# Kernel optimization log

Hardware: AMD Instinct MI355X
Metric: run time of the kernel (lower is better)

## Reference

```python
"""One inference step of a 4-layer hybrid decoder trunk (YOCO-style dual path).

Layers 0..DEPTH//2-1 : Mamba-2 SSD mixers (grouped B/C heads, causal depthwise conv on x/B/C,
                       chunked state-space-duality scan, SiLU-gated grouped RMSNorm).
Layers DEPTH//2..    : dilated sliding-window attention (LongNet mixture of dilations) whose
                       K/V is computed ONCE from the residual after the last SSD layer and shared.
Every layer: pre-RMSNorm -> mixer -> residual add -> Gemma-3n style per-layer input embedding
(sigmoid-gated projection of p[i]) added to the residual.

Inputs:
  x_prompt (BATCH, SEQ, D_MODEL), x_sample (DEC_BATCH, DEC_SEQ, D_MODEL)
  state_ssm  (DEPTH//2, DEC_BATCH, SSM_HEADS, SSM_HEADDIM, D_STATE)   SSD recurrent state
  state_conv (DEPTH//2, DEC_BATCH, CONV_K-1, CONV_DIM)                last conv input rows
  cache_kv_g{1,2,3} (DEC_BATCH, min(W_g, PAST_LEN), 2, ATT_KV_HEADS, ATT_HEAD_DIM)
                    shared window K/V buffers (k post QK-norm + rotary, v), W_g = 128, 512, 2048
  p_prompt (DEPTH, BATCH, SEQ, 256), p_sample (DEPTH, DEC_BATCH, DEC_SEQ, 256)
  weights (see setup_inputs)
Output tuple:
  (y_prompt (BATCH, SEQ, D_MODEL),
   y_sample (DEC_BATCH, DEC_SEQ, D_MODEL),
   ssm_prompt  (DEPTH//2, BATCH, SSM_HEADS, SSM_HEADDIM, D_STATE),
   conv_prompt (DEPTH//2, BATCH, CONV_K-1, CONV_DIM),
   ssm_sample  (DEPTH//2, DEC_BATCH, SSM_HEADS, SSM_HEADDIM, D_STATE),
   conv_sample (DEPTH//2, DEC_BATCH, CONV_K-1, CONV_DIM),
   kv_prompt_g1/g2/g3 (BATCH, min(W_g, SEQ), 2, ATT_KV_HEADS, ATT_HEAD_DIM)  window buffers left by the prompt,
   kv_sample_g1/g2/g3 (DEC_BATCH, DEC_SEQ, 2, ATT_KV_HEADS, ATT_HEAD_DIM)    new K/V rows of the sample tokens)
"""
import math
import jax, jax.numpy as jnp
from jax import lax

D_MODEL = 1024
BATCH = 2
SEQ = 8192
DEPTH = 4
DEC_BATCH = 32
DEC_SEQ = 8
PAST_LEN = 8192

N_A_LAYERS = DEPTH // 2
N_B_LAYERS = DEPTH - N_A_LAYERS
EXPAND = 2
D_INNER = EXPAND * D_MODEL
SSM_HEADDIM = 64
SSM_HEADS = D_INNER // SSM_HEADDIM
SSM_GROUPS = 4
D_STATE = 128
CONV_K = 4
CONV_DIM = D_INNER + 2 * SSM_GROUPS * D_STATE
SSD_CHUNK = 128
M_IN_DIM = D_INNER + CONV_DIM + SSM_HEADS
ATT_HEAD_DIM = 64
ATT_HEADS = D_MODEL // ATT_HEAD_DIM
ATT_KV_HEADS = 4
ATT_REP = ATT_HEADS // ATT_KV_HEADS
DILATION_GROUPS = ((128, 1), (512, 4), (2048, 16))
N_DGROUPS = len(DILATION_GROUPS)
ATT_WIDTH = ATT_HEADS * ATT_HEAD_DIM
KV_DIM = 2 * N_DGROUPS * ATT_KV_HEADS * ATT_HEAD_DIM
Q_BLOCK = 128
ROPE_THETA = 10000.0
PLE_DIM = 256
EPS = 1e-6


def rms_norm(x, w):
    xf = x.astype(jnp.float32)
    y = xf * lax.rsqrt(jnp.mean(xf * xf, axis=-1, keepdims=True) + EPS)
    return (y * w.astype(jnp.float32)).astype(x.dtype)


def rope(x, pos):
    half = x.shape[-1] // 2
    inv = 1.0 / (ROPE_THETA ** (jnp.arange(half, dtype=jnp.float32) / half))
    ang = pos.astype(jnp.float32)[:, None] * inv[None, :]
    ang = ang.reshape((ang.shape[0],) + (1,) * (x.ndim - 3) + (half,))
    cos, sin = jnp.cos(ang), jnp.sin(ang)
    xf = x.astype(jnp.float32)
    x1, x2 = xf[..., :half], xf[..., half:]
    return jnp.concatenate([x1 * cos - x2 * sin, x2 * cos + x1 * sin], axis=-1).astype(x.dtype)


def ssd(x, dt, A, B, C, h0, chunk):
    b, L, nh, p = x.shape
    g, n = B.shape[2], B.shape[3]
    r = nh // g
    c = L // chunk
    f32 = jnp.float32
    x = x.astype(f32).reshape(b, c, chunk, g, r, p)
    dt = dt.astype(f32).reshape(b, c, chunk, g, r)
    B = B.astype(f32).reshape(b, c, chunk, g, n)
    C = C.astype(f32).reshape(b, c, chunk, g, n)
    acum = jnp.cumsum(dt * A.reshape(g, r), axis=2)
    causal = jnp.tril(jnp.ones((chunk, chunk), dtype=bool))
    seg = acum[:, :, :, None] - acum[:, :, None, :]
    decay_ls = jnp.exp(jnp.where(causal[None, None, :, :, None, None], seg, -jnp.inf))
    xdt = x * dt[..., None]
    cb = jnp.einsum('bclgn,bcsgn->bclsg', C, B)
    y_diag = jnp.einsum('bclsgr,bcsgrp->bclgrp', cb[..., None] * decay_ls, xdt)
    decay_end = jnp.exp(acum[:, :, -1:] - acum)
    states = jnp.einsum('bcsgn,bcsgrp->bcgrpn', B, xdt * decay_end[..., None])
    chunk_decay = jnp.exp(acum[:, :, -1])

    def step(h, inp):
        dec, st = inp
        return h * dec[..., None, None] + st, h

    h_final, h_in = lax.scan(step, h0.astype(f32).reshape(b, g, r, p, n),
                             (jnp.moveaxis(chunk_decay, 1, 0), jnp.moveaxis(states, 1, 0)))
    y_off = jnp.einsum('bclgn,cbgrpn->bclgrp', C, h_in) * jnp.exp(acum)[..., None]
    y = (y_diag + y_off).reshape(b, L, nh, p)
    return y, h_final.reshape(b, nh, p, n)


def mamba_mixer(u, conv_state, ssm_state, in_w, conv_w, conv_b, dt_bias, A_log, d_skip, norm_w, out_w):
    b, L, _ = u.shape
    proj = u @ in_w
    z = proj[..., :D_INNER]
    xbc = proj[..., D_INNER:D_INNER + CONV_DIM]
    dt_raw = proj[..., D_INNER + CONV_DIM:]
    xpad = jnp.concatenate([conv_state.astype(xbc.dtype), xbc], axis=1)
    new_conv = xpad[:, xpad.shape[1] - (CONV_K - 1):]
    acc = conv_b + xpad[:, 0:L] * conv_w[0]
    for k in range(1, CONV_K):
        acc = acc + xpad[:, k:k + L] * conv_w[k]
    xbc = jax.nn.silu(acc)
    xs = xbc[..., :D_INNER]
    Bm = xbc[..., D_INNER:D_INNER + SSM_GROUPS * D_STATE].reshape(b, L, SSM_GROUPS, D_STATE)
    Cm = xbc[..., D_INNER + SSM_GROUPS * D_STATE:].reshape(b, L, SSM_GROUPS, D_STATE)
    dt = jax.nn.softplus((dt_raw + dt_bias).astype(jnp.float32))
    A = -jnp.exp(A_log.astype(jnp.float32))
    xh = xs.reshape(b, L, SSM_HEADS, SSM_HEADDIM)
    y, h = ssd(xh, dt, A, Bm, Cm, ssm_state, math.gcd(L, SSD_CHUNK))
    y = y + xh.astype(jnp.float32) * d_skip.astype(jnp.float32)[:, None]
    y = y.reshape(b, L, D_INNER) * jax.nn.silu(z.astype(jnp.float32))
    yg = y.reshape(b, L, SSM_GROUPS, D_INNER // SSM_GROUPS)
    yg = yg * lax.rsqrt(jnp.mean(yg * yg, axis=-1, keepdims=True) + EPS)
    y = yg.reshape(b, L, D_INNER) * norm_w.astype(jnp.float32)
    return y.astype(u.dtype) @ out_w, new_conv, h.astype(ssm_state.dtype)


def shared_kv(h, pos, kv_norm_w, kv_w, k_norm_w):
    b, L, _ = h.shape
    kv = (rms_norm(h, kv_norm_w) @ kv_w).reshape(b, L, 2, N_DGROUPS, ATT_KV_HEADS, ATT_HEAD_DIM)
    k = rope(rms_norm(kv[:, :, 0], k_norm_w), pos)
    return k, kv[:, :, 1]


def dilated_attend(q, kv_groups, rows_groups):
    b, Lq = q.shape[:2]
    outs, lses = [], []
    for gi in range(N_DGROUPS):
        window, dil = DILATION_GROUPS[gi]
        k, v = kv_groups[gi]
        n_keys = window // dil + 1
        idx = rows_groups[gi][:, None] - dil * jnp.arange(n_keys, dtype=jnp.int32)[None, :]
        valid = idx >= 0
        idx = jnp.maximum(idx, 0)
        kg = jnp.take(k, idx, axis=1)
        vg = jnp.take(v, idx, axis=1)
        qg = q[:, :, gi].reshape(b, Lq, ATT_KV_HEADS, ATT_REP, ATT_HEAD_DIM)
        s = jnp.einsum('bqkrd,bqjkd->bqkrj', qg, kg).astype(jnp.float32)
        s = jnp.where(valid[None, :, None, None, :], s, -jnp.inf)
        lse = jax.nn.logsumexp(s, axis=-1)
        pr = jnp.exp(s - lse[..., None])
        o = jnp.einsum('bqkrj,bqjkd->bqkrd', pr.astype(vg.dtype), vg)
        outs.append(o.astype(jnp.float32))
        lses.append(lse)
    wts = jax.nn.softmax(jnp.stack(lses, axis=0), axis=0)
    o = jnp.sum(jnp.stack(outs, axis=0) * wts[..., None], axis=0)
    return o.reshape(b, Lq, ATT_HEADS, ATT_HEAD_DIM)


def prompt_attend(q, k, v):
    b, L = q.shape[:2]
    nb = L // Q_BLOCK
    kvs = [(k[:, :, g], v[:, :, g]) for g in range(N_DGROUPS)]
    qb = jnp.moveaxis(q.reshape((b, nb, Q_BLOCK) + q.shape[2:]), 1, 0)
    starts = jnp.arange(nb, dtype=jnp.int32) * Q_BLOCK

    def blk(args):
        qi, st = args
        rows = st + jnp.arange(Q_BLOCK, dtype=jnp.int32)
        return dilated_attend(qi, kvs, [rows] * N_DGROUPS)

    o = lax.map(blk, (qb, starts))
    return jnp.moveaxis(o, 0, 1).reshape(b, L, ATT_HEADS, ATT_HEAD_DIM)


def attn_mixer(u, pos, attend, in_w, q_norm_w, out_w):
    b, L, _ = u.shape
    proj = u @ in_w
    q = proj[..., :N_DGROUPS * ATT_WIDTH].reshape(b, L, N_DGROUPS, ATT_HEADS, ATT_HEAD_DIM)
    gate = proj[..., N_DGROUPS * ATT_WIDTH:]
    q = rope(rms_norm(q, q_norm_w), pos) * (ATT_HEAD_DIM ** -0.5)
    o = attend(q)
    y = o.reshape(b, L, ATT_WIDTH) * jax.nn.silu(gate.astype(jnp.float32))
    return y.astype(u.dtype) @ out_w


def ple_add(h, p_i, ple_w_i, gate_w_i, ple_norm_i):
    gate = jax.nn.sigmoid((rms_norm(h, ple_norm_i) @ gate_w_i).astype(jnp.float32))
    return h + (gate * (p_i @ ple_w_i).astype(jnp.float32)).astype(h.dtype)


def trunk(x, p, pos, conv_states, ssm_states, make_attend, W):
    h = x
    new_conv, new_ssm = [], []
    k_sh, v_sh, attend = None, None, None
    for i in range(DEPTH):
        if i < N_A_LAYERS:
            u = rms_norm(h, W['norm_w'][i])
            out, c_new, s_new = mamba_mixer(u, conv_states[i], ssm_states[i], W['m_in_w'][i], W['m_conv_w'][i],
                                            W['m_conv_b'][i], W['m_dt_bias'][i], W['m_A_log'][i], W['m_D'][i],
                                            W['m_norm_w'][i], W['m_out_w'][i])
            new_conv.append(c_new)
            new_ssm.append(s_new)
        else:
            if i == N_A_LAYERS:
                k_sh, v_sh = shared_kv(h, pos, W['kv_norm_w'], W['kv_w'], W['k_norm_w'])
                attend = make_attend(k_sh, v_sh)
            j = i - N_A_LAYERS
            u = rms_norm(h, W['norm_w'][i])
            out = attn_mixer(u, pos, attend, W['a_in_w'][j], W['a_q_norm_w'][j], W['a_out_w'][j])
        h = h + out
        h = ple_add(h, p[i], W['ple_w'][i], W['ple_gate_w'][i], W['ple_norm_w'][i])
    return h, jnp.stack(new_conv, axis=0), jnp.stack(new_ssm, axis=0), k_sh, v_sh


def setup_inputs(seed: int = 0) -> dict:
    key = jax.random.key(seed)
    ks = jax.random.split(key, 32)
    f32 = jnp.float32

    def nrm(k, shape):
        return jax.random.normal(k, shape, f32)

    dt0 = jnp.exp(jax.random.uniform(ks[0], (N_A_LAYERS, SSM_HEADS), f32) * (math.log(0.1) - math.log(0.001)) + math.log(0.001))
    dt_bias = dt0 + jnp.log(-jnp.expm1(-dt0))
    A_log = jnp.log(jax.random.uniform(ks[1], (N_A_LAYERS, SSM_HEADS), f32, 1.0, 16.0))
    win_len = [min(w, PAST_LEN) for (w, _) in DILATION_GROUPS]
    return {
        'x_prompt': nrm(ks[2], (BATCH, SEQ, D_MODEL)),
        'x_sample': nrm(ks[3], (DEC_BATCH, DEC_SEQ, D_MODEL)),
        'state_ssm': 0.1 * nrm(ks[4], (N_A_LAYERS, DEC_BATCH, SSM_HEADS, SSM_HEADDIM, D_STATE)),
        'state_conv': nrm(ks[5], (N_A_LAYERS, DEC_BATCH, CONV_K - 1, CONV_DIM)),
        'cache_kv_g1': nrm(ks[6], (DEC_BATCH, win_len[0], 2, ATT_KV_HEADS, ATT_HEAD_DIM)),
        'cache_kv_g2': nrm(ks[7], (DEC_BATCH, win_len[1], 2, ATT_KV_HEADS, ATT_HEAD_DIM)),
        'cache_kv_g3': nrm(ks[8], (DEC_BATCH, win_len[2], 2, ATT_KV_HEADS, ATT_HEAD_DIM)),
        'p_prompt': nrm(ks[9], (DEPTH, BATCH, SEQ, PLE_DIM)),
        'p_sample': nrm(ks[10], (DEPTH, DEC_BATCH, DEC_SEQ, PLE_DIM)),
        'norm_w': 1.0 + 0.02 * nrm(ks[11], (DEPTH, D_MODEL)),
        'm_in_w': nrm(ks[12], (N_A_LAYERS, D_MODEL, M_IN_DIM)) * D_MODEL ** -0.5,
        'm_conv_w': nrm(ks[13], (N_A_LAYERS, CONV_K, CONV_DIM)) * CONV_K ** -0.5,
        'm_conv_b': 0.02 * nrm(ks[14], (N_A_LAYERS, CONV_DIM)),
        'm_dt_bias': dt_bias,
        'm_A_log': A_log,
        'm_D': 1.0 + 0.02 * nrm(ks[15], (N_A_LAYERS, SSM_HEADS)),
        'm_norm_w': 1.0 + 0.02 * nrm(ks[16], (N_A_LAYERS, D_INNER)),
        'm_out_w': nrm(ks[17], (N_A_LAYERS, D_INNER, D_MODEL)) * D_INNER ** -0.5,
        'kv_norm_w': 1.0 + 0.02 * nrm(ks[18], (D_MODEL,)),
        'kv_w': nrm(ks[19], (D_MODEL, KV_DIM)) * D_MODEL ** -0.5,
        'k_norm_w': 1.0 + 0.02 * nrm(ks[20], (ATT_HEAD_DIM,)),
        'a_in_w': nrm(ks[21], (N_B_LAYERS, D_MODEL, (N_DGROUPS + 1) * ATT_WIDTH)) * D_MODEL ** -0.5,
        'a_q_norm_w': 1.0 + 0.02 * nrm(ks[22], (N_B_LAYERS, ATT_HEAD_DIM)),
        'a_out_w': nrm(ks[23], (N_B_LAYERS, ATT_WIDTH, D_MODEL)) * ATT_WIDTH ** -0.5,
        'ple_w': nrm(ks[24], (DEPTH, PLE_DIM, D_MODEL)) * PLE_DIM ** -0.5,
        'ple_gate_w': nrm(ks[25], (DEPTH, D_MODEL, D_MODEL)) * D_MODEL ** -0.5,
        'ple_norm_w': 1.0 + 0.02 * nrm(ks[26], (DEPTH, D_MODEL)),
    }


def reference(x_prompt, x_sample, state_ssm, state_conv, cache_kv_g1, cache_kv_g2, cache_kv_g3,
              p_prompt, p_sample, norm_w, m_in_w, m_conv_w, m_conv_b, m_dt_bias, m_A_log, m_D,
              m_norm_w, m_out_w, kv_norm_w, kv_w, k_norm_w, a_in_w, a_q_norm_w, a_out_w,
              ple_w, ple_gate_w, ple_norm_w):
    W = {'norm_w': norm_w, 'm_in_w': m_in_w, 'm_conv_w': m_conv_w, 'm_conv_b': m_conv_b,
         'm_dt_bias': m_dt_bias, 'm_A_log': m_A_log, 'm_D': m_D, 'm_norm_w': m_norm_w,
         'm_out_w': m_out_w, 'kv_norm_w': kv_norm_w, 'kv_w': kv_w, 'k_norm_w': k_norm_w,
         'a_in_w': a_in_w, 'a_q_norm_w': a_q_norm_w, 'a_out_w': a_out_w, 'ple_w': ple_w,
         'ple_gate_w': ple_gate_w, 'ple_norm_w': ple_norm_w}

    b_p, seq = x_prompt.shape[0], x_prompt.shape[1]
    pos_p = jnp.arange(seq, dtype=jnp.int32)
    conv0 = jnp.zeros((N_A_LAYERS, b_p, CONV_K - 1, CONV_DIM), x_prompt.dtype)
    ssm0 = jnp.zeros((N_A_LAYERS, b_p, SSM_HEADS, SSM_HEADDIM, D_STATE), x_prompt.dtype)
    y_prompt, conv_p, ssm_p, k_p, v_p = trunk(x_prompt, p_prompt, pos_p, conv0, ssm0,
                                              lambda k, v: (lambda q: prompt_attend(q, k, v)), W)
    lw = [min(w, seq) for (w, _) in DILATION_GROUPS]
    kv_p1 = jnp.stack([k_p[:, seq - lw[0]:, 0], v_p[:, seq - lw[0]:, 0]], axis=2)
    kv_p2 = jnp.stack([k_p[:, seq - lw[1]:, 1], v_p[:, seq - lw[1]:, 1]], axis=2)
    kv_p3 = jnp.stack([k_p[:, seq - lw[2]:, 2], v_p[:, seq - lw[2]:, 2]], axis=2)

    dec_seq = x_sample.shape[1]
    pos_s = PAST_LEN + jnp.arange(dec_seq, dtype=jnp.int32)
    caches = (cache_kv_g1, cache_kv_g2, cache_kv_g3)

    def sample_make_attend(k, v):
        kvs = [(jnp.concatenate([caches[g][:, :, 0].astype(k.dtype), k[:, :, g]], axis=1),
                jnp.concatenate([caches[g][:, :, 1].astype(v.dtype), v[:, :, g]], axis=1))
               for g in range(N_DGROUPS)]
        rows = [caches[g].shape[1] + jnp.arange(dec_seq, dtype=jnp.int32) for g in range(N_DGROUPS)]
        return lambda q: dilated_attend(q, kvs, rows)

    y_sample, conv_s, ssm_s, k_s, v_s = trunk(x_sample, p_sample, pos_s, state_conv, state_ssm,
                                              sample_make_attend, W)
    kv_s1 = jnp.stack([k_s[:, :, 0], v_s[:, :, 0]], axis=2)
    kv_s2 = jnp.stack([k_s[:, :, 1], v_s[:, :, 1]], axis=2)
    kv_s3 = jnp.stack([k_s[:, :, 2], v_s[:, :, 2]], axis=2)
    return (y_prompt, y_sample, ssm_p, conv_p, ssm_s, conv_s, kv_p1, kv_p2, kv_p3, kv_s1, kv_s2, kv_s3)
```

## Files before the change

### kernel.hip

```cpp
#include <hip/hip_runtime.h>
#include <cstdio>
#include <cstdint>

#define LAS __attribute__((address_space(3)))
#define RLX_AGENT __ATOMIC_RELAXED, __HIP_MEMORY_SCOPE_AGENT
typedef unsigned short bf16;
typedef float f32x4 __attribute__((ext_vector_type(4)));
typedef float f32x2 __attribute__((ext_vector_type(2)));
typedef unsigned u32x4 __attribute__((ext_vector_type(4)));
typedef unsigned u32x2 __attribute__((ext_vector_type(2)));
typedef short bf16x8 __attribute__((ext_vector_type(8)));
typedef __bf16 bf16x2_t __attribute__((ext_vector_type(2)));

__device__ __forceinline__ unsigned pk2(float lo, float hi) { f32x2 v = {lo, hi}; bf16x2_t b = __builtin_convertvector(v, bf16x2_t); return __builtin_bit_cast(unsigned, b); }
__device__ __forceinline__ float bflo(unsigned u) { return __uint_as_float(u << 16); }
__device__ __forceinline__ float bfhi(unsigned u) { return __uint_as_float(u & 0xffff0000u); }
__device__ __forceinline__ float bf1(bf16 h) { return __uint_as_float(((unsigned)h) << 16); }
__device__ __forceinline__ void unpack8(const u32x4 v, float* f) { f[0] = bflo(v.x); f[1] = bfhi(v.x); f[2] = bflo(v.y); f[3] = bfhi(v.y); f[4] = bflo(v.z); f[5] = bfhi(v.z); f[6] = bflo(v.w); f[7] = bfhi(v.w); }
__device__ __forceinline__ u32x4 pack8(const float* f) { u32x4 v; v.x = pk2(f[0], f[1]); v.y = pk2(f[2], f[3]); v.z = pk2(f[4], f[5]); v.w = pk2(f[6], f[7]); return v; }
__device__ __forceinline__ float silu_f(float x) { return x / (1.f + __expf(-x)); }
__device__ __forceinline__ float sigmoid_f(float x) { return 1.f / (1.f + __expf(-x)); }
__device__ __forceinline__ float softplus_f(float x) { return x > 20.f ? x : log1pf(__expf(x)); }
__device__ __forceinline__ float wave_sum(float v) {
#pragma unroll
    for (int o = 1; o < 64; o <<= 1) v += __shfl_xor(v, o);
    return v;
}
__device__ __forceinline__ float wave_max(float v) {
#pragma unroll
    for (int o = 1; o < 64; o <<= 1) v = fmaxf(v, __shfl_xor(v, o));
    return v;
}

#define XB_TMO      128
#define XB_XCNT(j)  (256  + 64 * (j))
#define XB_XSUB(j)  (1280 + 64 * (j))
#define XB_XGEN(j)  (2304 + 64 * (j))
#define XB_TOP      3328
#define XB_TOPGEN   3392
#define XCD_BAR_WORDS 3456
#define XB_SPIN_CAP (1u << 18)

__device__ __forceinline__ unsigned xb_ld(unsigned* p)              { return __hip_atomic_load(p, __ATOMIC_RELAXED, __HIP_MEMORY_SCOPE_AGENT); }
__device__ __forceinline__ unsigned xb_add(unsigned* p, unsigned v) { return __hip_atomic_fetch_add(p, v, __ATOMIC_RELAXED, __HIP_MEMORY_SCOPE_AGENT); }
__device__ __forceinline__ unsigned xb_xcc_id() { return (unsigned)__builtin_amdgcn_s_getreg((3 << 11) | 20) & 0xFu; }
#define XB_SPIN(cond, bar) do { unsigned _sp = 0; while (cond) { __builtin_amdgcn_s_sleep(1); \
    if ((++_sp & 255u) == 0u) { if (xb_ld(&(bar)[XB_TMO])) break; if (_sp > XB_SPIN_CAP) { atomicAdd(&(bar)[XB_TMO], 1u); break; } } } } while (0)

struct XcdBarrier { unsigned* bar; unsigned x; volatile LAS unsigned* st; };

__device__ __forceinline__ XcdBarrier xcd_barrier_post(unsigned* bar, volatile LAS unsigned* st) {
    XcdBarrier b; b.bar = bar; b.x = xb_xcc_id(); b.st = st;
    if (threadIdx.x == 0) (void)xb_add(&bar[XB_XCNT(b.x)], 1u);
    return b;
}
__device__ __forceinline__ void xcd_barrier_complete(unsigned* bar, unsigned x, unsigned& nloc, unsigned& nx) {
    const unsigned G = gridDim.x * gridDim.y * gridDim.z;
    unsigned sum, cnt, mine, sp = 0u;
    for (;;) {
        sum = 0u; cnt = 0u; mine = 0u;
#pragma unroll
        for (unsigned j = 0; j < 16; ++j) { const unsigned c = xb_ld(&bar[XB_XCNT(j)]); sum += c; cnt += (c > 0u) ? 1u : 0u; mine = (j == x) ? c : mine; }
        if (sum == G) break;
        __builtin_amdgcn_s_sleep(1);
        if ((++sp & 255u) == 0u) { if (xb_ld(&bar[XB_TMO])) break; if (sp > XB_SPIN_CAP) { atomicAdd(&bar[XB_TMO], 1u); break; } }
    }
    nloc = mine > 0u ? mine : 1u; nx = cnt > 0u ? cnt : 1u;
}
__device__ __forceinline__ void xcd_barrier(const XcdBarrier& b) {
    asm volatile("s_waitcnt vmcnt(0)" ::: "memory");
    __syncthreads();
    if (threadIdx.x == 0) {
        unsigned* bar = b.bar;
        __builtin_amdgcn_s_waitcnt(0);
        unsigned nloc = b.st[0], nx = b.st[1];
        if (nloc == 0u) { xcd_barrier_complete(bar, b.x, nloc, nx); b.st[0] = nloc; b.st[1] = nx; }
        const unsigned old = xb_add(&bar[XB_XSUB(b.x)], 1u);
        const unsigned gen = old / nloc;
        if (old + 1u == (gen + 1u) * nloc) {
            __builtin_amdgcn_fence(__ATOMIC_RELEASE, "agent");
            asm volatile("s_waitcnt vmcnt(0)" ::: "memory");
            const unsigned og = xb_add(&bar[XB_TOP], 1u);
            const unsigned tg = og / nx;
            if (og + 1u == (tg + 1u) * nx) xb_add(&bar[XB_TOPGEN], 1u);
            else XB_SPIN(xb_ld(&bar[XB_TOPGEN]) == tg, bar);
            __builtin_amdgcn_fence(__ATOMIC_ACQUIRE, "agent");
            xb_add(&bar[XB_XGEN(b.x)], 1u);
            asm volatile("s_waitcnt vmcnt(0)" ::: "memory");
        } else {
            XB_SPIN(xb_ld(&bar[XB_XGEN(b.x)]) == gen, bar);
            __builtin_amdgcn_fence(__ATOMIC_ACQUIRE, "agent");
            asm volatile("s_waitcnt vmcnt(0)" ::: "memory");
        }
    }
    __syncthreads();
}
namespace pg8 {
#define PG8_LAS __attribute__((address_space(3)))
typedef unsigned short bf16_t;
typedef short bf16x8 __attribute__((ext_vector_type(8)));
typedef float f32x4 __attribute__((ext_vector_type(4)));
typedef unsigned u32x4 __attribute__((ext_vector_type(4)));
constexpr int BM = 256, BK = 64, HALF = 128, HTB = HALF * BK * 2  , STAGE_BYTES = 8 * HTB, NXCD = 8, WGM = 8;

__host__ __device__ __forceinline__ int lds_byte(int r, int c) { const int st = (r >> 4) * 2 + (c >> 5), rr = r & 15, cc = c & 31, ob = rr * 64 + cc * 2; return st * 1024 + (ob ^ (((ob >> 9) & 1) << 5)); }
__host__ __device__ __forceinline__ void stage_rc(int b, int& R, int& C) { const int st = b / 1024, sb = b % 1024, swz = sb ^ (((sb >> 9) & 1) << 5); R = (st >> 1) * 16 + swz / 64; C = (st & 1) * 32 + (swz % 64) / 2; }
__host__ __device__ __forceinline__ int perm32(int rho) { const int n = rho >> 4, i = rho & 15; return 8 * (i >> 2) + 4 * n + (i & 3); }

struct Unit { int pm, pn; };
struct Gemm { const bf16_t* A; const bf16_t* Bt; int M, N, K; };

struct StaticOrder {
    int nM, nN, nwg, G, c;
    __host__ __device__ void init(int M, int N, int G_, int c_) { nM = M / BM; nN = N / BM; nwg = nM * nN; G = G_; c = c_; }
    __host__ __device__ bool next(int i, Unit& u) const {
        const long L = (long)i * G + c; if (L >= nwg) return false;
        int wgid = (int)L; { const int q = nwg / NXCD, r = nwg % NXCD, xcd = wgid % NXCD, off = wgid / NXCD; wgid = (xcd < r ? xcd * (q + 1) : r * (q + 1) + (xcd - r) * q) + off; }
        const int nig = WGM * nN, gid = wgid / nig, fm = gid * WGM, gsz = (nM - fm) < WGM ? (nM - fm) : WGM;
        u.pm = fm + ((wgid % nig) % gsz); u.pn = (wgid % nig) / gsz; return true;
    }
    __device__ __forceinline__ void a_ready(const Unit&) const {}
    __device__ __forceinline__ void done(const Unit&) const {}
};

template <class Epi, class Sched, bool ALIGN_EPI = false, bool SP2 = false>
__device__ __forceinline__ void gemm_phase(PG8_LAS unsigned char* lds, const Gemm g, const Sched& S, const Epi& E) {
    int tid_l = threadIdx.x; asm volatile("" : "+v"(tid_l));
    const int tid = tid_l, wid = __builtin_amdgcn_readfirstlane(tid >> 6), lane = tid & 63, wr = wid >> 2, wc = wid & 3, fr = lane & 15, fq = lane >> 4;
    const int K = g.K, nt = K / BK;
    unsigned voffA[2], voffB[2];
#pragma unroll
    for (int i = 0; i < 2; ++i) { int R, C; stage_rc(tid * 16 + i * 8192, R, C); const int Rb = Epi::PERM ? ((R & ~31) + perm32(R & 31)) : R;
        voffA[i] = (unsigned)(R * K + C) * 2u; voffB[i] = (unsigned)(Rb * K + C) * 2u; }
    const size_t kstep = (size_t)(BK * 2);
    const size_t hstep = (size_t)HALF * K * 2;
    const size_t tstep = 2 * hstep;
    const unsigned ldsw = (unsigned)wid * 1024u;
    const int aoff = lds_byte(wr * 64 + fr, fq * 8), boff = lds_byte(wc * 32 + fr, fq * 8);
#define PG8_SA(b, h) (((b) * 2 + (h)) * HTB)
#define PG8_SB(b, h) ((4 + (b) * 2 + (h)) * HTB)
#define PG8_STAGE(bufoff, gbase, voff) do { _Pragma("unroll") for (int _i = 0; _i < 2; ++_i) \
        __builtin_amdgcn_global_load_lds((const unsigned*)((const char*)(gbase) + (voff)[_i]), (PG8_LAS unsigned*)(lds + (bufoff) + ldsw + _i * 8192), 16, 0, 0); } while (0)
#define PG8_LDA(dst, b, h) do { _Pragma("unroll") for (int m = 0; m < 4; ++m) _Pragma("unroll") for (int k = 0; k < 2; ++k) dst[m][k] = *(const PG8_LAS bf16x8*)(lds + PG8_SA(b, h) + aoff + m * 2048 + k * 1024); } while (0)
#define PG8_LDB(dst, b, h) do { _Pragma("unroll") for (int n = 0; n < 2; ++n) _Pragma("unroll") for (int k = 0; k < 2; ++k) dst[n][k] = *(const PG8_LAS bf16x8*)(lds + PG8_SB(b, h) + boff + n * 2048 + k * 1024); } while (0)
#define PG8_MMA(ai, bj, At, Bt) do { __builtin_amdgcn_s_setprio(1); _Pragma("unroll") for (int m = 0; m < 4; ++m) _Pragma("unroll") for (int n = 0; n < 2; ++n) _Pragma("unroll") for (int k = 0; k < 2; ++k) \
        acc[ai][bj][m][n] = __builtin_amdgcn_mfma_f32_16x16x32_bf16(Bt[n][k], At[m][k], acc[ai][bj][m][n], 0, 0, 0); __builtin_amdgcn_s_setprio(0); } while (0)
#define PG8_WAIT_V(n) asm volatile("s_waitcnt vmcnt(" #n ")" ::: "memory")
#define PG8_WAIT_L(n) asm volatile("s_waitcnt lgkmcnt(" #n ")" ::: "memory")
#define PG8_BAR __builtin_amdgcn_s_barrier()
#define PG8_SCHED __builtin_amdgcn_sched_barrier(0)
    Unit cur, nxt; int ui = 0;
    if (!S.next(0, cur)) return;
    f32x4 acc[2][2][4][2];
#pragma unroll
    for (int a = 0; a < 2; ++a)
#pragma unroll
        for (int b = 0; b < 2; ++b)
#pragma unroll
            for (int m = 0; m < 4; ++m)
#pragma unroll
                for (int n = 0; n < 2; ++n) acc[a][b][m][n] = (f32x4){0.f, 0.f, 0.f, 0.f};
    bf16x8 At[4][2], B0[2][2], B1[2][2];
    const char* cA = (const char*)g.A + (size_t)cur.pm * tstep; const char* cB = (const char*)g.Bt + (size_t)cur.pn * tstep;
    S.a_ready(cur);
    if constexpr (SP2) {
        PG8_STAGE(PG8_SB(0, 0), cB, voffB); PG8_STAGE(PG8_SB(0, 1), cB + hstep, voffB); PG8_STAGE(PG8_SA(0, 0), cA, voffA); PG8_STAGE(PG8_SA(0, 1), cA + hstep, voffA);
        if (wr == 1) PG8_BAR;
        PG8_WAIT_V(2); PG8_BAR;
        PG8_STAGE(PG8_SB(1, 0), cB + kstep, voffB); PG8_STAGE(PG8_SA(1, 0), cA + kstep, voffA); PG8_STAGE(PG8_SB(1, 1), cB + hstep + kstep, voffB);
        PG8_WAIT_V(6); PG8_BAR;
    } else {
        PG8_STAGE(PG8_SB(0, 0), cB, voffB); PG8_STAGE(PG8_SA(0, 0), cA, voffA); PG8_STAGE(PG8_SB(0, 1), cB + hstep, voffB); PG8_STAGE(PG8_SA(0, 1), cA + hstep, voffA);
        if (wr == 1) PG8_BAR;
        PG8_WAIT_V(4); PG8_BAR;
        PG8_STAGE(PG8_SB(1, 0), cB + kstep, voffB); PG8_STAGE(PG8_SA(1, 0), cA + kstep, voffA); PG8_STAGE(PG8_SB(1, 1), cB + hstep + kstep, voffB);
        PG8_WAIT_V(6); PG8_BAR;
    }
    for (;;) {
        const bool has_next = S.next(ui + 1, nxt);
        const char* nA = has_next ? (const char*)g.A + (size_t)nxt.pm * tstep : cA; const char* nB = has_next ? (const char*)g.Bt + (size_t)nxt.pn * tstep : cB;
        for (int t = 0; t < nt; t += 2) {
            const bool last = (t == nt - 2);
            const char* a1 = cA + (size_t)(t + 1) * kstep;
            const char* a2 = last ? nA : cA + (size_t)(t + 2) * kstep; const char* b2 = last ? nB : cB + (size_t)(t + 2) * kstep;
            const char* a3 = a2 + kstep; const char* b3 = b2 + kstep;
            if (last && has_next) S.a_ready(nxt);
            if constexpr (SP2) {
            PG8_LDB(B0, 0, 0); PG8_LDB(B1, 0, 1); PG8_SCHED; PG8_LDA(At, 0, 0); PG8_STAGE(PG8_SA(1, 1), a1 + hstep, voffA);
            PG8_WAIT_V(8); PG8_WAIT_L(0); PG8_BAR; PG8_MMA(0, 0, At, B0); PG8_MMA(0, 1, At, B1); PG8_BAR; PG8_SCHED;
            PG8_LDA(At, 0, 1); PG8_STAGE(PG8_SB(0, 0), b2, voffB); PG8_STAGE(PG8_SB(0, 1), b2 + hstep, voffB); PG8_STAGE(PG8_SA(0, 0), a2, voffA);
            PG8_WAIT_V(8); PG8_WAIT_L(0); PG8_BAR; PG8_MMA(1, 0, At, B0); PG8_MMA(1, 1, At, B1); PG8_BAR; PG8_SCHED;
            PG8_LDB(B0, 1, 0); PG8_LDB(B1, 1, 1); PG8_SCHED; PG8_LDA(At, 1, 0); PG8_STAGE(PG8_SA(0, 1), a2 + hstep, voffA);
            PG8_WAIT_V(8); PG8_WAIT_L(0); PG8_BAR; PG8_MMA(0, 0, At, B0); PG8_MMA(0, 1, At, B1); PG8_BAR; PG8_SCHED;
            PG8_LDA(At, 1, 1); PG8_STAGE(PG8_SB(1, 0), b3, voffB); PG8_STAGE(PG8_SB(1, 1), b3 + hstep, voffB); PG8_STAGE(PG8_SA(1, 0), a3, voffA);
            PG8_WAIT_V(8); PG8_WAIT_L(0); PG8_BAR; PG8_MMA(1, 0, At, B0); PG8_MMA(1, 1, At, B1); PG8_BAR; PG8_SCHED;
            } else {
            PG8_LDB(B0, 0, 0); PG8_SCHED; PG8_LDA(At, 0, 0); PG8_STAGE(PG8_SA(1, 1), a1 + hstep, voffA);
            PG8_WAIT_L(8); PG8_BAR; PG8_WAIT_L(0); PG8_MMA(0, 0, At, B0); PG8_BAR; PG8_SCHED;
            PG8_LDB(B1, 0, 1); PG8_STAGE(PG8_SB(0, 0), b2, voffB);
            PG8_BAR; PG8_WAIT_L(0); PG8_MMA(0, 1, At, B1); PG8_BAR;
            PG8_LDA(At, 0, 1); PG8_STAGE(PG8_SA(0, 0), a2, voffA);
            PG8_BAR; PG8_WAIT_L(0); PG8_MMA(1, 0, At, B0); PG8_BAR; PG8_SCHED;
            PG8_STAGE(PG8_SB(0, 1), b2 + hstep, voffB);
            PG8_WAIT_V(6); PG8_BAR; PG8_MMA(1, 1, At, B1); PG8_BAR;
            PG8_LDB(B0, 1, 0); PG8_SCHED; PG8_LDA(At, 1, 0); PG8_STAGE(PG8_SA(0, 1), a2 + hstep, voffA);
            PG8_WAIT_L(8); PG8_BAR; PG8_WAIT_L(0); PG8_MMA(0, 0, At, B0); PG8_BAR; PG8_SCHED;
            PG8_LDB(B1, 1, 1); PG8_STAGE(PG8_SB(1, 0), b3, voffB);
            PG8_BAR; PG8_WAIT_L(0); PG8_MMA(0, 1, At, B1); PG8_BAR;
            PG8_LDA(At, 1, 1); PG8_STAGE(PG8_SA(1, 0), a3, voffA);
            PG8_BAR; PG8_WAIT_L(0); PG8_MMA(1, 0, At, B0); PG8_BAR; PG8_SCHED;
            PG8_STAGE(PG8_SB(1, 1), b3 + hstep, voffB);
            PG8_WAIT_V(6); PG8_BAR; PG8_MMA(1, 1, At, B1); PG8_BAR;
            }
        }
        if constexpr (ALIGN_EPI) { if (wr == 0) PG8_BAR; }
        if constexpr (!Epi::AFTER_DRAIN) { E(acc, cur, wr, wc, fr, fq); S.done(cur); }
        if (!has_next) break;
#pragma unroll
        for (int a = 0; a < 2; ++a)
#pragma unroll
            for (int b = 0; b < 2; ++b)
#pragma unroll
                for (int m = 0; m < 4; ++m)
#pragma unroll
                    for (int n = 0; n < 2; ++n) acc[a][b][m][n] = (f32x4){0.f, 0.f, 0.f, 0.f};
        cur = nxt; cA = nA; cB = nB; ++ui;
        if constexpr (ALIGN_EPI) { if (wr == 1) PG8_BAR; }
    }
    PG8_WAIT_V(0);
    if constexpr (!ALIGN_EPI) { if (wr == 0) PG8_BAR; }
    PG8_BAR;
    if constexpr (Epi::AFTER_DRAIN) { E.fused(acc, cur, wr, wc, fr, fq, lds, wid, lane); S.done(cur); }
#undef PG8_SA
#undef PG8_SB
#undef PG8_STAGE
#undef PG8_LDA
#undef PG8_LDB
#undef PG8_MMA
#undef PG8_WAIT_V
#undef PG8_WAIT_L
#undef PG8_BAR
#undef PG8_SCHED
}
}

constexpr int DM = 1024, TP = 16384, TSM = 256, TT = 16640, SEQ = 8192;
constexpr int DIN = 2048, CONVD = 3072, NH = 32, DST = 128;
constexpr int MINW = 5152, MINP = 5376;
constexpr float EPS = 1e-6f;
constexpr size_t MiB = 1u << 20;
constexpr size_t O_Y = 0, O_SSMP = 17039360, O_CONVP = 18087936, O_SSMS = 18124800, O_CONVS = 34902016;
constexpr size_t O_KVP1 = 35491840, O_KVP2 = 35622912, O_KVP3 = 36147200, O_KVS1 = 38244352, O_KVS2 = 38375424, O_KVS3 = 38506496;
constexpr size_t WS_CTL = 0, WS_SSQ = 1 * MiB, WS_ZERO_BYTES = 2 * MiB;
constexpr size_t WS_WIN0 = 2 * MiB, WS_WIN1 = 13 * MiB, WS_WOUT0 = 24 * MiB, WS_WOUT1 = 28 * MiB, WS_WKVA = 32 * MiB, WS_WAIN1 = 43 * MiB;
constexpr size_t WS_WAOUT0 = 51 * MiB, WS_WAOUT1 = 53 * MiB, WS_WG0 = 55 * MiB, WS_WP0 = 63 * MiB;
constexpr size_t WS_ROPEC = 65 * MiB, WS_ROPES = 66 * MiB + 512 * 1024;
constexpr size_t WS_HB = 68 * MiB, WS_PBUFA = 101 * MiB, WS_PBUFB = 110 * MiB, WS_PP = 119 * MiB;
constexpr size_t WS_DTRAW = 152 * MiB, WS_DTC = 155 * MiB, WS_ACU = 157 * MiB, WS_XSS = 159 * MiB, WS_YSRAW = 162 * MiB;
constexpr size_t WS_ZB = 164 * MiB, WS_XBC = 229 * MiB, WS_XT = 327 * MiB, WS_BROW = 391 * MiB, WS_BT = 407 * MiB, WS_CROW = 423 * MiB, WS_STATES = 439 * MiB;
constexpr size_t WS_YB = WS_XBC;
constexpr size_t WS_GATE = WS_ZB, WS_Q = WS_XBC, WS_KVRAW = WS_XT, WS_KN = WS_BROW, WS_KSS = WS_CROW, WS_VSS = WS_CROW + 1 * MiB, WS_VT = WS_STATES, WS_OB = WS_STATES + 24 * MiB;
constexpr size_t WS_END = 503 * MiB;
constexpr int CW_BAR = 4096;
constexpr int ROPE_ROWS = 8200;

constexpr int RING_BYTES = 143360, MISC_OFF = RING_BYTES + 320, LDS_BYTES = 147456;

struct Args { const float* in[27]; float* out; unsigned char* ws; unsigned long long dup; int ph_lo, ph_hi; };

struct Ctx {
    LAS unsigned char* lds;
    int tid, lane, wave, vcu, G;
    int gw, ngw;
    const float* const* in; float* out; unsigned char* ws;
};

template <int C1, int C2, int C3, int LD0, int LD1, int LD2, bool HAS_DT>
struct EpiSplit {
    static constexpr bool PERM = true, AFTER_DRAIN = false;
    const float* ssq; bf16* p0; bf16* p1; bf16* p2; float* dt;
    template <int LD> __device__ __forceinline__ void seg(const f32x4 (&acc)[2][2][4][2], bf16* base, unsigned row0, unsigned col0) const {
#pragma unroll
        for (int ai = 0; ai < 2; ++ai)
#pragma unroll
            for (int m = 0; m < 4; ++m) { const unsigned r = row0 + ai * 128 + m * 16; bf16* rowp = base + (r * (unsigned)LD + col0); const float s = rsqrtf(ssq[r] * (1.f / 1024.f) + EPS);
#pragma unroll
                for (int bj = 0; bj < 2; ++bj) { const f32x4 v0 = acc[ai][bj][m][0] * s, v1 = acc[ai][bj][m][1] * s;
                    u32x4 w; w.x = pk2(v0[0], v0[1]); w.y = pk2(v0[2], v0[3]); w.z = pk2(v1[0], v1[1]); w.w = pk2(v1[2], v1[3]);
                    *(u32x4*)(rowp + bj * 128) = w; } }
    }
    __device__ __forceinline__ void operator()(const f32x4 (&acc)[2][2][4][2], const pg8::Unit& u, int wr, int wc, int fr, int fq) const {
        const int colt = u.pn * 256; const unsigned row0 = u.pm * 256 + wr * 64 + fr; const unsigned cw = wc * 32 + 8 * fq;
        if (colt >= C3) {
            if (HAS_DT && wc == 0) {
#pragma unroll
                for (int ai = 0; ai < 2; ++ai)
#pragma unroll
                    for (int m = 0; m < 4; ++m) { const unsigned r = row0 + ai * 128 + m * 16; float* o = dt + (r * 32u + 8 * fq); const float s = rsqrtf(ssq[r] * (1.f / 1024.f) + EPS);
                        *(f32x4*)o = acc[ai][0][m][0] * s; *(f32x4*)(o + 4) = acc[ai][0][m][1] * s; }
            }
            return;
        }
        if (colt < C1) seg<LD0>(acc, p0, row0, colt + cw);
        else if (colt < C2) seg<LD1>(acc, p1, row0, colt - C1 + cw);
        else seg<LD2>(acc, p2, row0, colt - C2 + cw);
    }
};

template <int MODE> struct EpiRes {
    static constexpr bool PERM = true, AFTER_DRAIN = false;
    float* H; bf16* HB; float* ssq_out; const float* ssq_in; const bf16* PP; float* Hout;
    __device__ __forceinline__ void operator()(const f32x4 (&acc)[2][2][4][2], const pg8::Unit& u, int wr, int wc, int fr, int fq) const {
        const int row0 = u.pm * 256 + wr * 64 + fr, col0 = u.pn * 256 + wc * 32 + 8 * fq;
#pragma unroll
        for (int ai = 0; ai < 2; ++ai)
#pragma unroll
            for (int m = 0; m < 4; ++m) {
                const int r = row0 + ai * 128 + m * 16; const size_t off = (size_t)r * DM + col0;
                float rs = 1.f; if (MODE == 1) rs = rsqrtf(ssq_in[r] * (1.f / 1024.f) + EPS);
                float ss = 0.f;
#pragma unroll
                for (int bj = 0; bj < 2; ++bj) {
                    const f32x4 b0 = *(const f32x4*)(H + off + bj * 128), b1 = *(const f32x4*)(H + off + bj * 128 + 4);
                    f32x4 d0 = acc[ai][bj][m][0], d1 = acc[ai][bj][m][1];
                    if (MODE == 1) {
                        const u32x4 pv = *(const u32x4*)(PP + off + bj * 128); float pf[8]; unpack8(pv, pf);
#pragma unroll
                        for (int j = 0; j < 4; ++j) { d0[j] = sigmoid_f(d0[j] * rs) * pf[j]; d1[j] = sigmoid_f(d1[j] * rs) * pf[4 + j]; }
                    }
                    const f32x4 h0 = b0 + d0, h1 = b1 + d1;
                    *(f32x4*)(Hout + off + bj * 128) = h0; *(f32x4*)(Hout + off + bj * 128 + 4) = h1;
                    u32x4 w; w.x = pk2(h0[0], h0[1]); w.y = pk2(h0[2], h0[3]); w.z = pk2(h1[0], h1[1]); w.w = pk2(h1[2], h1[3]);
                    *(u32x4*)(HB + off + bj * 128) = w;
                    ss += (h0[0] * h0[0] + h0[1] * h0[1]) + (h0[2] * h0[2] + h0[3] * h0[3]) + (h1[0] * h1[0] + h1[1] * h1[1]) + (h1[2] * h1[2] + h1[3] * h1[3]);
                }
                ss += __shfl_xor(ss, 16); ss += __shfl_xor(ss, 32);
                if (fq == 0 && ssq_out != nullptr) atomicAdd(ssq_out + r, ss);
                if (m & 1) asm volatile("" ::: "memory");
            }
    }
};

struct EpiPlain {
    static constexpr bool PERM = true, AFTER_DRAIN = false;
    bf16* O; int ld;
    __device__ __forceinline__ void operator()(const f32x4 (&acc)[2][2][4][2], const pg8::Unit& u, int wr, int wc, int fr, int fq) const {
        const int row0 = u.pm * 256 + wr * 64 + fr, col0 = u.pn * 256 + wc * 32 + 8 * fq;
#pragma unroll
        for (int ai = 0; ai < 2; ++ai)
#pragma unroll
            for (int m = 0; m < 4; ++m) { bf16* rowp = O + (size_t)(row0 + ai * 128 + m * 16) * ld + col0;
#pragma unroll
                for (int bj = 0; bj < 2; ++bj) { const f32x4 v0 = acc[ai][bj][m][0], v1 = acc[ai][bj][m][1];
                    u32x4 w; w.x = pk2(v0[0], v0[1]); w.y = pk2(v0[2], v0[3]); w.z = pk2(v1[0], v1[1]); w.w = pk2(v1[2], v1[3]);
                    *(u32x4*)(rowp + bj * 128) = w; } }
    }
};

__device__ __forceinline__ void transpose_item(const float* __restrict__ W, int K, int Nsrc, bf16* __restrict__ WT, int row_off, const float* __restrict__ scale,
                                               LAS float* scr, int kb, int nb, int lane) {
    const int k0 = 64 * kb, n0 = 32 * nb;
    const int c = lane & 7;
    if (n0 >= Nsrc) {
#pragma unroll
        for (int j = 0; j < 4; ++j) { const int n = (lane >> 3) + 8 * j; *(u32x4*)(WT + (size_t)(row_off + n0 + n) * K + k0 + 8 * c) = (u32x4){0u, 0u, 0u, 0u}; }
        return;
    }
#pragma unroll 8
    for (int i = 0; i < 32; ++i) { const int kk = 2 * i + (lane >> 5); float v = W[(size_t)(k0 + kk) * Nsrc + n0 + (lane & 31)]; if (scale) v *= scale[k0 + kk]; scr[kk * 33 + (lane & 31)] = v; }
    asm volatile("s_waitcnt lgkmcnt(0)" ::: "memory");
#pragma unroll
    for (int j = 0; j < 4; ++j) { const int n = (lane >> 3) + 8 * j; const LAS float* s = scr + (8 * c) * 33 + n;
        u32x4 o; o.x = pk2(s[0 * 33], s[1 * 33]); o.y = pk2(s[2 * 33], s[3 * 33]); o.z = pk2(s[4 * 33], s[5 * 33]); o.w = pk2(s[6 * 33], s[7 * 33]);
        *(u32x4*)(WT + (size_t)(row_off + n0 + n) * K + k0 + 8 * c) = o; }
    asm volatile("s_waitcnt lgkmcnt(0)" ::: "memory");
}

struct WJob { const float* W; const float* scale; bf16* WT; int K, Nsrc, Ndst, row_off; };

__device__ __forceinline__ void p0_prologue(const Ctx& C) {
    LAS float* scr = (LAS float*)(C.lds + C.wave * 16384);
    unsigned char* ws = C.ws;
#pragma unroll 1
    for (int job = 0; job < 20; ++job) {
        WJob J;
        if (job < 2)       { J = {C.in[10] + (size_t)job * 1024 * MINW, C.in[9] + job * 1024, (bf16*)(ws + (job ? WS_WIN1 : WS_WIN0)), 1024, MINW, MINP, 0}; }
        else if (job < 4)  { const int i = job - 2; J = {C.in[17] + (size_t)i * 2048 * 1024, C.in[16] + i * 2048, (bf16*)(ws + (i ? WS_WOUT1 : WS_WOUT0)), 2048, 1024, 1024, 0}; }
        else if (job == 4) { J = {C.in[19], C.in[18], (bf16*)(ws + WS_WKVA), 1024, 1536, 1536, 0}; }
        else if (job == 5) { J = {C.in[21], C.in[9] + 2 * 1024, (bf16*)(ws + WS_WKVA), 1024, 4096, 4096, 1536}; }
        else if (job == 6) { J = {C.in[21] + (size_t)1024 * 4096, C.in[9] + 3 * 1024, (bf16*)(ws + WS_WAIN1), 1024, 4096, 4096, 0}; }
        else if (job < 9)  { const int i = job - 7; J = {C.in[23] + (size_t)i * 1024 * 1024, nullptr, (bf16*)(ws + (i ? WS_WAOUT1 : WS_WAOUT0)), 1024, 1024, 1024, 0}; }
        else if (job < 13) { const int i = job - 9; J = {C.in[25] + (size_t)i * 1024 * 1024, C.in[26] + i * 1024, (bf16*)(ws + WS_WG0 + (size_t)i * 2 * MiB), 1024, 1024, 1024, 0}; }
        else if (job < 17) { const int i = job - 13; J = {C.in[24] + (size_t)i * 256 * 1024, nullptr, (bf16*)(ws + WS_WP0 + (size_t)i * 512 * 1024), 256, 1024, 1024, 0}; }
        else break;
        const int nblk = J.Ndst / 32, nitems = (J.K / 64) * nblk;
        for (int it = C.gw; it < nitems; it += C.ngw) transpose_item(J.W, J.K, J.Nsrc, J.WT, J.row_off, J.scale, scr, it / nblk, it % nblk, C.lane);
    }
    {
        float* H = C.out; bf16* HB = (bf16*)(ws + WS_OB); float* ssq = (float*)(ws + WS_SSQ);
        for (int m = C.gw; m < TT; m += C.ngw) {
            const float* xrow = (m < TP) ? C.in[0] + (size_t)m * DM : C.in[1] + (size_t)(m - TP) * DM;
            const f32x4* xr = (const f32x4*)xrow + C.lane;
            f32x4 v[4]; float s = 0.f;
#pragma unroll
            for (int j = 0; j < 4; ++j) { v[j] = xr[64 * j]; s += (v[j][0] * v[j][0] + v[j][1] * v[j][1]) + (v[j][2] * v[j][2] + v[j][3] * v[j][3]); }
            s = wave_sum(s);
            f32x4* ho = (f32x4*)(H + (size_t)m * DM) + C.lane; u32x2* bo = (u32x2*)(HB + (size_t)m * DM) + C.lane;
#pragma unroll
            for (int j = 0; j < 4; ++j) { ho[64 * j] = v[j]; u32x2 w; w.x = pk2(v[j][0], v[j][1]); w.y = pk2(v[j][2], v[j][3]); bo[64 * j] = w; }
            if (C.lane == 0) ssq[m] = s;
        }
    }
    {
        float* rc = (float*)(ws + WS_ROPEC); float* rsn = (float*)(ws + WS_ROPES);
        const int gt = C.gw * 64 + C.lane, ngt = C.ngw * 64;
        for (int e = gt; e < ROPE_ROWS * 32; e += ngt) {
            const int pos = e >> 5, i = e & 31;
            const float inv = 1.0f / powf(10000.0f, (float)i / 32.0f);
            const float ang = (float)pos * inv;
            rc[e] = cosf(ang); rsn[e] = sinf(ang);
        }
    }
}

__device__ __forceinline__ void convert_p(const Ctx& C, int layer, bf16* dst) {
    const float* pp = C.in[7] + (size_t)layer * TP * 256; const float* ps = C.in[8] + (size_t)layer * TSM * 256;
    const int gt = C.gw * 64 + C.lane, ngt = C.ngw * 64;
    for (int e = gt; e < TT * 32; e += ngt) {
        const int row = e >> 5, c = (e & 31) * 8;
        const float* src = (row < TP) ? pp + (size_t)row * 256 + c : ps + (size_t)(row - TP) * 256 + c;
        const f32x4 a = *(const f32x4*)src, b = *(const f32x4*)(src + 4);
        u32x4 w; w.x = pk2(a[0], a[1]); w.y = pk2(a[2], a[3]); w.z = pk2(b[0], b[1]); w.w = pk2(b[2], b[3]);
        *(u32x4*)(dst + (size_t)row * 256 + c) = w;
    }
}

__device__ __forceinline__ void p2_conv(const Ctx& C, int layer) {
    unsigned char* ws = C.ws;
    const bf16* XBC = (const bf16*)(ws + WS_XBC);
    bf16* XT = (bf16*)(ws + WS_XT); bf16* BROW = (bf16*)(ws + WS_BROW); bf16* BT = (bf16*)(ws + WS_BT); bf16* CROW = (bf16*)(ws + WS_CROW);
    const float* cw = C.in[11] + (size_t)layer * 4 * CONVD; const float* cbias = C.in[12] + (size_t)layer * CONVD;
    for (int unit = blockIdx.x; unit < 128 * 12; unit += C.G) {
        const int cidx = unit / 12, cb = unit % 12;
        const int c8 = cb * 32 + (C.tid >> 4), run = C.tid & 15, ch = c8 * 8;
        const int tok0 = cidx * 128 + run * 8, sseq0 = (cidx & 63) * 128 + run * 8;
        float w[4][8], o[8][8];
#pragma unroll
        for (int k = 0; k < 4; ++k) { const f32x4 a = *(const f32x4*)(cw + k * CONVD + ch), b = *(const f32x4*)(cw + k * CONVD + ch + 4);
#pragma unroll
            for (int i = 0; i < 4; ++i) { w[k][i] = a[i]; w[k][4 + i] = b[i]; } }
        { const f32x4 a = *(const f32x4*)(cbias + ch), b = *(const f32x4*)(cbias + ch + 4);
#pragma unroll
            for (int j = 0; j < 8; ++j)
#pragma unroll
                for (int i = 0; i < 4; ++i) { o[j][i] = a[i]; o[j][4 + i] = b[i]; } }
        u32x4 raw[11];
#pragma unroll
        for (int r = 0; r < 11; ++r) { raw[r] = (u32x4){0u, 0u, 0u, 0u}; if (sseq0 + r - 3 >= 0) raw[r] = *(const u32x4*)(XBC + (size_t)(tok0 + r - 3) * CONVD + ch); }
#pragma unroll
        for (int r = 0; r < 11; ++r) { float x[8]; unpack8(raw[r], x);
#pragma unroll
            for (int j = 0; j < 8; ++j) { const int k = r - j; if (k >= 0 && k < 4) {
#pragma unroll
                for (int i = 0; i < 8; ++i) o[j][i] += w[k][i] * x[i]; } } }
#pragma unroll
        for (int j = 0; j < 8; ++j)
#pragma unroll
            for (int i = 0; i < 8; ++i) o[j][i] = silu_f(o[j][i]);
        if (ch < DIN) {
            const int head = ch >> 6, p0 = ch & 63;
#pragma unroll
            for (int i = 0; i < 8; ++i) { float t[8];
#pragma unroll
                for (int j = 0; j < 8; ++j) t[j] = o[j][i];
                *(u32x4*)(XT + ((size_t)(cidx * 32 + head) * 64 + p0 + i) * 128 + run * 8) = pack8(t); }
        } else if (ch < DIN + 512) {
            const int g = (ch - DIN) >> 7, n0 = (ch - DIN) & 127;
#pragma unroll
            for (int j = 0; j < 8; ++j) *(u32x4*)(BROW + ((size_t)(cidx * 4 + g) * 128 + run * 8 + j) * 128 + n0) = pack8(o[j]);
#pragma unroll
            for (int i = 0; i < 8; ++i) { float t[8];
#pragma unroll
                for (int j = 0; j < 8; ++j) t[j] = o[j][i];
                *(u32x4*)(BT + ((size_t)(cidx * 4 + g) * 128 + n0 + i) * 128 + run * 8) = pack8(t); }
        } else {
            const int g = (ch - DIN - 512) >> 7, n0 = (ch - DIN - 512) & 127;
#pragma unroll
            for (int j = 0; j < 8; ++j) *(u32x4*)(CROW + ((size_t)(cidx * 4 + g) * 128 + run * 8 + j) * 128 + n0) = pack8(o[j]);
        }
        if ((cidx & 63) == 63 && run == 15) {
            const int b = cidx >> 6;
#pragma unroll
            for (int j = 0; j < 3; ++j) { float x[8]; unpack8(raw[8 + j], x); float* dst = C.out + O_CONVP + ((size_t)(layer * 2 + b) * 3 + j) * CONVD + ch;
                *(f32x4*)dst = (f32x4){x[0], x[1], x[2], x[3]}; *(f32x4*)(dst + 4) = (f32x4){x[4], x[5], x[6], x[7]}; }
        }
    }
    {
        const float* cst = C.in[3] + (size_t)layer * 32 * 3 * CONVD; float* XSS = (float*)(ws + WS_XSS);
        const int gt = C.gw * 64 + C.lane, ngt = C.ngw * 64;
        for (int e = gt; e < 32 * 384; e += ngt) {
            const int sb = e / 384, ch = (e % 384) * 8;
            float w[4][8], xin[11][8];
#pragma unroll
            for (int k = 0; k < 4; ++k) { const f32x4 a = *(const f32x4*)(cw + k * CONVD + ch), b = *(const f32x4*)(cw + k * CONVD + ch + 4);
#pragma unroll
                for (int i = 0; i < 4; ++i) { w[k][i] = a[i]; w[k][4 + i] = b[i]; } }
            float bs[8]; { const f32x4 a = *(const f32x4*)(cbias + ch), b = *(const f32x4*)(cbias + ch + 4);
#pragma unroll
                for (int i = 0; i < 4; ++i) { bs[i] = a[i]; bs[4 + i] = b[i]; } }
#pragma unroll
            for (int r = 0; r < 3; ++r) { const float* s = cst + ((size_t)sb * 3 + r) * CONVD + ch; const f32x4 a = *(const f32x4*)s, b = *(const f32x4*)(s + 4);
#pragma unroll
                for (int i = 0; i < 4; ++i) { xin[r][i] = a[i]; xin[r][4 + i] = b[i]; } }
#pragma unroll
            for (int r = 0; r < 8; ++r) { const u32x4 v = *(const u32x4*)(XBC + (size_t)(TP + sb * 8 + r) * CONVD + ch); unpack8(v, xin[3 + r]); }
#pragma unroll
            for (int j = 0; j < 8; ++j) { float o[8];
#pragma unroll
                for (int i = 0; i < 8; ++i) { float a = bs[i];
#pragma unroll
                    for (int k = 0; k < 4; ++k) a += w[k][i] * xin[j + k][i];
                    o[i] = silu_f(a); }
                float* dst = XSS + (size_t)(sb * 8 + j) * CONVD + ch;
                *(f32x4*)dst = (f32x4){o[0], o[1], o[2], o[3]}; *(f32x4*)(dst + 4) = (f32x4){o[4], o[5], o[6], o[7]}; }
#pragma unroll
            for (int j = 0; j < 3; ++j) { float* dst = C.out + O_CONVS + ((size_t)(layer * 32 + sb) * 3 + j) * CONVD + ch;
                *(f32x4*)dst = (f32x4){xin[8 + j][0], xin[8 + j][1], xin[8 + j][2], xin[8 + j][3]}; *(f32x4*)(dst + 4) = (f32x4){xin[8 + j][4], xin[8 + j][5], xin[8 + j][6], xin[8 + j][7]}; }
        }
    }
    {
        const float* DTRAW = (const float*)(ws + WS_DTRAW); float* DTC = (float*)(ws + WS_DTC); float* ACU = (float*)(ws + WS_ACU);
        const float* dtb = C.in[13] + layer * 32; const float* alog = C.in[14] + layer * 32;
        for (int task = C.gw; task < 128 * 32; task += C.ngw) {
            const int cidx = task >> 5, head = task & 31;
            const int t = cidx * 128 + 2 * C.lane;
            const float A = -__expf(alog[head]), bsv = dtb[head];
            const float d0 = softplus_f(DTRAW[(size_t)t * 32 + head] + bsv), d1 = softplus_f(DTRAW[(size_t)(t + 1) * 32 + head] + bsv);
            const float a0 = d0 * A, a1 = d1 * A;
            float x = a0 + a1;
#pragma unroll
            for (int o = 1; o < 64; o <<= 1) { const float v = __shfl_up(x, o); if (C.lane >= o) x += v; }
            *(f32x2*)(DTC + (size_t)task * 128 + 2 * C.lane) = (f32x2){d0, d1};
            *(f32x2*)(ACU + (size_t)task * 128 + 2 * C.lane) = (f32x2){x - a1, x};
        }
    }
}

#define MFMA16(a, b, c) __builtin_amdgcn_mfma_f32_16x16x32_bf16((a), (b), (c), 0, 0, 0)

__device__ __forceinline__ void s1_task(const Ctx& C, int cidx, int head) {
    unsigned char* ws = C.ws;
    const bf16* xt = (const bf16*)(ws + WS_XT) + (size_t)(cidx * 32 + head) * 64 * 128;
    const bf16* bt = (const bf16*)(ws + WS_BT) + (size_t)(cidx * 4 + (head >> 3)) * 128 * 128;
    const float* dtc = (const float*)(ws + WS_DTC) + (size_t)(cidx * 32 + head) * 128;
    const float* acu = (const float*)(ws + WS_ACU) + (size_t)(cidx * 32 + head) * 128;
    bf16* st = (bf16*)(ws + WS_STATES) + (size_t)(cidx * 32 + head) * 64 * 128;
    const int fr = C.lane & 15, fq = C.lane >> 4;
    const float aend = acu[127];
    f32x4 acc[8][4];
#pragma unroll
    for (int a = 0; a < 8; ++a)
#pragma unroll
        for (int b = 0; b < 4; ++b) acc[a][b] = (f32x4){0.f, 0.f, 0.f, 0.f};
#pragma unroll 1
    for (int ks = 0; ks < 4; ++ks) {
        const int s0 = ks * 32 + 8 * fq;
        float wv[8];
        { const f32x4 d0 = *(const f32x4*)(dtc + s0), d1 = *(const f32x4*)(dtc + s0 + 4), a0 = *(const f32x4*)(acu + s0), a1 = *(const f32x4*)(acu + s0 + 4);
#pragma unroll
          for (int j = 0; j < 4; ++j) { wv[j] = d0[j] * __expf(aend - a0[j]); wv[4 + j] = d1[j] * __expf(aend - a1[j]); } }
        bf16x8 bfr[8];
#pragma unroll
        for (int nt = 0; nt < 8; ++nt) bfr[nt] = *(const bf16x8*)(bt + (size_t)(nt * 16 + fr) * 128 + s0);
#pragma unroll
        for (int pt = 0; pt < 4; ++pt) {
            const u32x4 raw = *(const u32x4*)(xt + (size_t)(pt * 16 + fr) * 128 + s0);
            float x[8]; unpack8(raw, x);
#pragma unroll
            for (int j = 0; j < 8; ++j) x[j] *= wv[j];
            const bf16x8 afr = __builtin_bit_cast(bf16x8, pack8(x));
#pragma unroll
            for (int nt = 0; nt < 8; ++nt) acc[nt][pt] = MFMA16(bfr[nt], afr, acc[nt][pt]);
        }
    }
#pragma unroll
    for (int nt = 0; nt < 8; ++nt)
#pragma unroll
        for (int pt = 0; pt < 4; ++pt) { u32x2 w; w.x = pk2(acc[nt][pt][0], acc[nt][pt][1]); w.y = pk2(acc[nt][pt][2], acc[nt][pt][3]);
            *(u32x2*)(st + (size_t)(pt * 16 + fr) * 128 + nt * 16 + 4 * fq) = w; }
}

__device__ __forceinline__ void ssd_sample_task(const Ctx& C, int layer, int sb, int head, LAS float* wl) {
    unsigned char* ws = C.ws;
    const float* XSS = (const float*)(ws + WS_XSS); const float* DTRAW = (const float*)(ws + WS_DTRAW); const bf16* ZB = (const bf16*)(ws + WS_ZB);
    float* YSRAW = (float*)(ws + WS_YSRAW);
    const float* h0 = C.in[2] + ((size_t)(layer * 32 + sb) * 32 + head) * 64 * 128;
    float* hout = C.out + O_SSMS + ((size_t)(layer * 32 + sb) * 32 + head) * 64 * 128;
    const int g = head >> 3, lane = C.lane, tok0 = sb * 8;
    LAS float* Bl = wl;
    LAS float* Cl = wl + 1024;
    LAS float* Xl = wl + 2048;
    LAS float* XWl = wl + 2560;
    LAS float* Gl = wl + 3072;
    LAS float* Sc = wl + 3136;
    const float A = -__expf(C.in[14][layer * 32 + head]), dtb = C.in[13][layer * 32 + head], Dh = C.in[15][layer * 32 + head];
    float dtv[8], ac[8];
    { float run = 0.f;
#pragma unroll
      for (int s = 0; s < 8; ++s) { dtv[s] = softplus_f(DTRAW[(size_t)(TP + tok0 + s) * 32 + head] + dtb); run += dtv[s] * A; ac[s] = run; } }
    const float ac7 = ac[7];
    if (lane == 0) {
#pragma unroll
        for (int s = 0; s < 8; ++s) { Sc[s] = dtv[s]; Sc[8 + s] = ac[s]; }
    }
#pragma unroll
    for (int s = 0; s < 8; ++s) {
        const float* row = XSS + (size_t)(tok0 + s) * CONVD;
        *(LAS f32x2*)(Bl + s * 128 + 2 * lane) = *(const f32x2*)(row + DIN + g * 128 + 2 * lane);
        *(LAS f32x2*)(Cl + s * 128 + 2 * lane) = *(const f32x2*)(row + DIN + 512 + g * 128 + 2 * lane);
        const float xv = row[head * 64 + lane];
        Xl[s * 64 + lane] = xv; XWl[s * 64 + lane] = xv * dtv[s] * __expf(ac7 - ac[s]);
    }
    asm volatile("s_waitcnt lgkmcnt(0)" ::: "memory");
#pragma unroll 1
    for (int l = 0; l < 8; ++l) {
        const f32x2 cv = *(LAS f32x2*)(Cl + l * 128 + 2 * lane); const float acl = Sc[8 + l];
#pragma unroll 1
        for (int s = 0; s <= l; ++s) {
            const f32x2 bv = *(LAS f32x2*)(Bl + s * 128 + 2 * lane);
            float d = wave_sum(cv[0] * bv[0] + cv[1] * bv[1]);
            d = d * __expf(acl - Sc[8 + s]) * Sc[s] + ((s == l) ? Dh : 0.f);
            if (lane == 0) Gl[l * 8 + s] = d;
        }
    }
    asm volatile("s_waitcnt lgkmcnt(0)" ::: "memory");
    const int pi = lane >> 3, nj = lane & 7;
    const float cd = __expf(ac7);
    const float eal = __expf(Sc[8 + nj]);
#pragma unroll 1
    for (int pb = 0; pb < 8; ++pb) {
        const int p = pb * 8 + pi;
        float xw[8], yo[8];
#pragma unroll
        for (int s = 0; s < 8; ++s) { xw[s] = XWl[s * 64 + p]; yo[s] = 0.f; }
        f32x4 hv[4];
#pragma unroll
        for (int nb = 0; nb < 4; ++nb) hv[nb] = *(const f32x4*)(h0 + (size_t)p * 128 + nb * 32 + nj * 4);
#pragma unroll
        for (int nb = 0; nb < 4; ++nb) {
            const int n = nb * 32 + nj * 4;
            const f32x4 h4 = hv[nb];
            f32x4 hn = h4 * cd;
#pragma unroll
            for (int s = 0; s < 8; ++s) { const f32x4 b4 = *(LAS f32x4*)(Bl + s * 128 + n), c4 = *(LAS f32x4*)(Cl + s * 128 + n);
                hn += b4 * xw[s];
                yo[s] += (c4[0] * h4[0] + c4[1] * h4[1]) + (c4[2] * h4[2] + c4[3] * h4[3]); }
            *(f32x4*)(hout + (size_t)p * 128 + n) = hn;
            __builtin_amdgcn_sched_barrier(0);
        }
        float mine = 0.f;
#pragma unroll
        for (int l = 0; l < 8; ++l) { float v = yo[l]; v += __shfl_xor(v, 1); v += __shfl_xor(v, 2); v += __shfl_xor(v, 4); if (nj == l) mine = v; }
        const int l = nj;
        float y = mine * eal;
#pragma unroll 1
        for (int s = 0; s <= l; ++s) y += Gl[l * 8 + s] * Xl[s * 64 + p];
        const float z = bf1(ZB[(size_t)(TP + tok0 + l) * DIN + head * 64 + p]);
        YSRAW[(size_t)(tok0 + l) * DIN + head * 64 + p] = y * silu_f(z);
    }
    asm volatile("s_waitcnt lgkmcnt(0)" ::: "memory");
}

__device__ __forceinline__ void s2_scan(const Ctx& C, int layer, int rep) {
    unsigned char* ws = C.ws;
    bf16* ST = (bf16*)(ws + WS_STATES); const float* ACU = (const float*)(ws + WS_ACU);
    bf16* STw = rep ? (bf16*)(ws + WS_XBC) : ST; float* fin = rep ? (float*)(ws + WS_XBC + 70 * MiB) : C.out + O_SSMP;
    for (int e = blockIdx.x * 512 + C.tid; e < 2 * 32 * 64 * 32; e += C.G * 512) {
        const int n4 = e & 31, p = (e >> 5) & 63, head = (e >> 11) & 31, b = e >> 16;
        f32x4 h = (f32x4){0.f, 0.f, 0.f, 0.f};
#pragma unroll 1
        for (int c0 = 0; c0 < 64; c0 += 8) {
            u32x2 raw[8]; float cdv[8];
#pragma unroll
            for (int k = 0; k < 8; ++k) { const int cidx = b * 64 + c0 + k;
                raw[k] = *(const u32x2*)(ST + ((size_t)(cidx * 32 + head) * 64 + p) * 128 + n4 * 4);
                cdv[k] = ACU[(size_t)(cidx * 32 + head) * 128 + 127]; }
#pragma unroll
            for (int k = 0; k < 8; ++k) { const int cidx = b * 64 + c0 + k;
                u32x2 w; w.x = pk2(h[0], h[1]); w.y = pk2(h[2], h[3]);
                *(u32x2*)(STw + ((size_t)(cidx * 32 + head) * 64 + p) * 128 + n4 * 4) = w;
                const f32x4 s = (f32x4){bflo(raw[k].x), bfhi(raw[k].x), bflo(raw[k].y), bfhi(raw[k].y)};
                h = h * __expf(cdv[k]) + s; }
        }
        *(f32x4*)(fin + (((size_t)(layer * 2 + b) * 32 + head) * 64 + p) * 128 + n4 * 4) = h;
    }
}
__device__ __forceinline__ void sample_norm(const Ctx& C) {
    unsigned char* ws = C.ws; const float* YSRAW = (const float*)(ws + WS_YSRAW); bf16* YB = (bf16*)(ws + WS_YB);
    for (int task = C.gw; task < 256 * 4; task += C.ngw) {
        const int row = task >> 2, g = task & 3;
        const float* src = YSRAW + (size_t)row * DIN + g * 512 + C.lane * 8;
        const f32x4 a = *(const f32x4*)src, b = *(const f32x4*)(src + 4);
        float ss = (a[0] * a[0] + a[1] * a[1]) + (a[2] * a[2] + a[3] * a[3]) + (b[0] * b[0] + b[1] * b[1]) + (b[2] * b[2] + b[3] * b[3]);
        ss = wave_sum(ss);
        const float rs = rsqrtf(ss * (1.f / 512.f) + EPS);
        u32x4 w; w.x = pk2(a[0] * rs, a[1] * rs); w.y = pk2(a[2] * rs, a[3] * rs); w.z = pk2(b[0] * rs, b[1] * rs); w.w = pk2(b[2] * rs, b[3] * rs);
        *(u32x4*)(YB + (size_t)(TP + row) * DIN + g * 512 + C.lane * 8) = w;
    }
}

constexpr int S3_LD = 136;
constexpr int S3_CS = 0, S3_CB = 128 * S3_LD * 2, S3_BS = 2 * 128 * S3_LD * 2;
constexpr int S3_YLD = 520;
__device__ __forceinline__ void s3_unit(const Ctx& C, int layer, int cidx, int g) {
    unsigned char* ws = C.ws;
    const bf16* CROW = (const bf16*)(ws + WS_CROW) + (size_t)(cidx * 4 + g) * 128 * 128;
    const bf16* BROW = (const bf16*)(ws + WS_BROW) + (size_t)(cidx * 4 + g) * 128 * 128;
    LAS bf16* Cs = (LAS bf16*)(C.lds + S3_CS); LAS bf16* Bs = (LAS bf16*)(C.lds + S3_BS); LAS bf16* CBs = (LAS bf16*)(C.lds + S3_CB);
    LAS bf16* Ys = (LAS bf16*)(C.lds + S3_BS);
    const int tid = C.tid, lane = C.lane, w = C.wave, fr = lane & 15, fq = lane >> 4;
#pragma unroll
    for (int i = 0; i < 4; ++i) { const int idx = tid + 512 * i, row = idx >> 4, chk = idx & 15;
        *(LAS u32x4*)(Cs + row * S3_LD + chk * 8) = *(const u32x4*)(CROW + row * 128 + chk * 8);
        *(LAS u32x4*)(Bs + row * S3_LD + chk * 8) = *(const u32x4*)(BROW + row * 128 + chk * 8); }
    __syncthreads();
    {
        f32x4 cb[8];
#pragma unroll
        for (int st = 0; st < 8; ++st) cb[st] = (f32x4){0.f, 0.f, 0.f, 0.f};
#pragma unroll
        for (int ks = 0; ks < 4; ++ks) {
            const bf16x8 cf = *(LAS bf16x8*)(Cs + (w * 16 + fr) * S3_LD + ks * 32 + 8 * fq);
#pragma unroll
            for (int st = 0; st < 8; ++st) if (st <= w) { const bf16x8 bf = *(LAS bf16x8*)(Bs + (st * 16 + fr) * S3_LD + ks * 32 + 8 * fq); cb[st] = MFMA16(bf, cf, cb[st]); }
        }
#pragma unroll
        for (int st = 0; st < 8; ++st) { u32x2 v; v.x = pk2(cb[st][0], cb[st][1]); v.y = pk2(cb[st][2], cb[st][3]);
            *(LAS u32x2*)(CBs + (w * 16 + fr) * S3_LD + st * 16 + 4 * fq) = v; }
    }
    __syncthreads();
    const int head = g * 8 + w;
    const bf16* xt = (const bf16*)(ws + WS_XT) + (size_t)(cidx * 32 + head) * 64 * 128;
    const bf16* hin = (const bf16*)(ws + WS_STATES) + (size_t)(cidx * 32 + head) * 64 * 128;
    const float* dtc = (const float*)(ws + WS_DTC) + (size_t)(cidx * 32 + head) * 128;
    const float* acu = (const float*)(ws + WS_ACU) + (size_t)(cidx * 32 + head) * 128;
    const float Dh = C.in[15][layer * 32 + head];
#pragma unroll 1
    for (int half = 0; half < 2; ++half) {
        f32x4 acc[4][4];
#pragma unroll
        for (int a = 0; a < 4; ++a)
#pragma unroll
            for (int b = 0; b < 4; ++b) acc[a][b] = (f32x4){0.f, 0.f, 0.f, 0.f};
#pragma unroll 1
        for (int ks = 0; ks < 4; ++ks) {
            bf16x8 hf[4];
#pragma unroll
            for (int pt = 0; pt < 4; ++pt) hf[pt] = *(const bf16x8*)(hin + (size_t)(pt * 16 + fr) * 128 + ks * 32 + 8 * fq);
#pragma unroll
            for (int lt = 0; lt < 4; ++lt) { const bf16x8 cf = *(LAS bf16x8*)(Cs + ((4 * half + lt) * 16 + fr) * S3_LD + ks * 32 + 8 * fq);
#pragma unroll
                for (int pt = 0; pt < 4; ++pt) acc[lt][pt] = MFMA16(hf[pt], cf, acc[lt][pt]); }
        }
        float al[4];
#pragma unroll
        for (int lt = 0; lt < 4; ++lt) { al[lt] = acu[(4 * half + lt) * 16 + fr]; const float e = __expf(al[lt]);
#pragma unroll
            for (int pt = 0; pt < 4; ++pt) acc[lt][pt] *= e; }
#pragma unroll 1
        for (int ks = 0; ks < 2 * half + 2; ++ks) {
            const int s0 = ks * 32 + 8 * fq;
            bf16x8 xf[4];
#pragma unroll
            for (int pt = 0; pt < 4; ++pt) xf[pt] = *(const bf16x8*)(xt + (size_t)(pt * 16 + fr) * 128 + s0);
            float ds[8], as[8];
            { const f32x4 d0 = *(const f32x4*)(dtc + s0), d1 = *(const f32x4*)(dtc + s0 + 4), a0 = *(const f32x4*)(acu + s0), a1 = *(const f32x4*)(acu + s0 + 4);
#pragma unroll
              for (int j = 0; j < 4; ++j) { ds[j] = d0[j]; ds[4 + j] = d1[j]; as[j] = a0[j]; as[4 + j] = a1[j]; } }
#pragma unroll
            for (int lt = 0; lt < 4; ++lt) if (4 * half + lt >= 2 * ks) {
                const int l = (4 * half + lt) * 16 + fr;
                const u32x4 raw = *(LAS u32x4*)(CBs + l * S3_LD + s0);
                float gv[8]; unpack8(raw, gv);
#pragma unroll
                for (int j = 0; j < 8; ++j) { const int s = s0 + j; float v = gv[j] * __expf(al[lt] - as[j]) * ds[j]; v = (s <= l) ? v : 0.f; gv[j] = (s == l) ? v + Dh : v; }
                const bf16x8 gf = __builtin_bit_cast(bf16x8, pack8(gv));
#pragma unroll
                for (int pt = 0; pt < 4; ++pt) acc[lt][pt] = MFMA16(xf[pt], gf, acc[lt][pt]);
            }
        }
#pragma unroll
        for (int lt = 0; lt < 4; ++lt)
#pragma unroll
            for (int pt = 0; pt < 4; ++pt) { u32x2 v; v.x = pk2(acc[lt][pt][0], acc[lt][pt][1]); v.y = pk2(acc[lt][pt][2], acc[lt][pt][3]);
                *(LAS u32x2*)(Ys + (lt * 16 + fr) * S3_YLD + w * 64 + pt * 16 + 4 * fq) = v; }
        __syncthreads();
        {
            const int lr = tid >> 3, oc = tid & 7; const size_t tok = (size_t)cidx * 128 + half * 64 + lr;
            const bf16* zrow = (const bf16*)(ws + WS_ZB) + tok * DIN + g * 512 + oc * 64;
            bf16* yrow = (bf16*)(ws + WS_YB) + tok * DIN + g * 512 + oc * 64;
            float v[8][8]; float ss = 0.f;
#pragma unroll
            for (int c = 0; c < 8; ++c) { const u32x4 yr = *(LAS u32x4*)(Ys + lr * S3_YLD + oc * 64 + c * 8); const u32x4 zr = *(const u32x4*)(zrow + c * 8);
                float zf[8]; unpack8(yr, v[c]); unpack8(zr, zf);
#pragma unroll
                for (int j = 0; j < 8; ++j) { v[c][j] *= silu_f(zf[j]); ss += v[c][j] * v[c][j]; } }
            ss += __shfl_xor(ss, 1); ss += __shfl_xor(ss, 2); ss += __shfl_xor(ss, 4);
            const float rs = rsqrtf(ss * (1.f / 512.f) + EPS);
#pragma unroll
            for (int c = 0; c < 8; ++c) {
#pragma unroll
                for (int j = 0; j < 8; ++j) v[c][j] *= rs;
                *(u32x4*)(yrow + c * 8) = pack8(v[c]); }
        }
        __syncthreads();
    }
}

template <int MODE>
__device__ __forceinline__ void side_gemm(const Ctx& C, const bf16* __restrict__ A, const bf16* __restrict__ Wt, int K,
                                          float* H, float* Hout, bf16* HB, float* ssq_out, const float* ssq_in, const bf16* PP, bf16* OUT) {
    const int lane = C.lane, w = C.wave, fr = lane & 15, fq = lane >> 4, tid = C.tid;
    LAS float* red = (LAS float*)C.lds;
    const int kper = K >> 3;
    for (int tile = C.vcu; tile < 256; tile += C.G) {
        const int rg = tile >> 4, cg = tile & 15;
        const bf16* ap = A + (size_t)(TP + rg * 16 + fr) * K + w * kper + 8 * fq;
        const bf16* wp = Wt + (size_t)(cg * 64 + fr) * K + w * kper + 8 * fq;
        f32x4 acc[4];
#pragma unroll
        for (int ct = 0; ct < 4; ++ct) acc[ct] = (f32x4){0.f, 0.f, 0.f, 0.f};
#pragma unroll 1
        for (int k0 = 0; k0 < kper; k0 += 128) {
            bf16x8 af[4], wf[4][4];
#pragma unroll
            for (int s = 0; s < 4; ++s) if (k0 + 32 * s < kper) {
                af[s] = *(const bf16x8*)(ap + k0 + 32 * s);
#pragma unroll
                for (int ct = 0; ct < 4; ++ct) wf[s][ct] = *(const bf16x8*)(wp + (size_t)ct * 16 * K + k0 + 32 * s);
            }
#pragma unroll
            for (int s = 0; s < 4; ++s) if (k0 + 32 * s < kper) {
#pragma unroll
                for (int ct = 0; ct < 4; ++ct) acc[ct] = MFMA16(wf[s][ct], af[s], acc[ct]);
            }
        }
#pragma unroll
        for (int ct = 0; ct < 4; ++ct) *(LAS f32x4*)(red + (w * 16 + fr) * 64 + ct * 16 + 4 * fq) = acc[ct];
        __syncthreads();
        if (tid < 256) {
            const int m = tid >> 4, c4 = (tid & 15) * 4;
            f32x4 v = (f32x4){0.f, 0.f, 0.f, 0.f};
#pragma unroll
            for (int ww = 0; ww < 8; ++ww) v += *(LAS f32x4*)(red + (ww * 16 + m) * 64 + c4);
            const int row = TP + rg * 16 + m; const size_t off = (size_t)row * DM + cg * 64 + c4;
            if (MODE == 2) {
                u32x2 o; o.x = pk2(v[0], v[1]); o.y = pk2(v[2], v[3]); *(u32x2*)(OUT + off) = o;
            } else {
                if (MODE == 1) {
                    const float rs = rsqrtf(ssq_in[row] * (1.f / 1024.f) + EPS);
                    const u32x2 pr = *(const u32x2*)(PP + off);
                    v[0] = sigmoid_f(v[0] * rs) * bflo(pr.x); v[1] = sigmoid_f(v[1] * rs) * bfhi(pr.x); v[2] = sigmoid_f(v[2] * rs) * bflo(pr.y); v[3] = sigmoid_f(v[3] * rs) * bfhi(pr.y);
                }
                const f32x4 h = *(const f32x4*)(H + off) + v;
                *(f32x4*)(Hout + off) = h;
                u32x2 o; o.x = pk2(h[0], h[1]); o.y = pk2(h[2], h[3]); *(u32x2*)(HB + off) = o;
                float ss = (h[0] * h[0] + h[1] * h[1]) + (h[2] * h[2] + h[3] * h[3]);
                ss += __shfl_xor(ss, 1); ss += __shfl_xor(ss, 2); ss += __shfl_xor(ss, 4); ss += __shfl_xor(ss, 8);
                if ((tid & 15) == 0 && ssq_out != nullptr) atomicAdd(ssq_out + row, ss);
            }
        }
        __syncthreads();
    }
}

__device__ __forceinline__ void p9_kvpass(const Ctx& C) {
    unsigned char* ws = C.ws;
    const bf16* KVRAW = (const bf16*)(ws + WS_KVRAW); bf16* KN = (bf16*)(ws + WS_KN); bf16* VT = (bf16*)(ws + WS_VT);
    float* KSS = (float*)(ws + WS_KSS); float* VSS = (float*)(ws + WS_VSS);
    const float* ropec = (const float*)(ws + WS_ROPEC); const float* ropes = (const float*)(ws + WS_ROPES);
    const float* knw = C.in[20];
    const int lane = C.lane, q4 = lane & 3;
    float wk[16];
#pragma unroll
    for (int j = 0; j < 8; ++j) { wk[j] = knw[8 * q4 + j]; wk[8 + j] = knw[32 + 8 * q4 + j]; }
    for (int pass = C.gw; pass < TT * 12 / 16; pass += C.ngw) {
        const int hr = pass * 16 + (lane >> 2), row = hr / 12, gk = hr % 12, gi = gk >> 2, kh = gk & 3;
        const bf16* src = KVRAW + (size_t)row * 1536 + gk * 64 + 8 * q4;
        float k[16], v[16];
        unpack8(*(const u32x4*)src, k); unpack8(*(const u32x4*)(src + 32), k + 8);
        unpack8(*(const u32x4*)(src + 768), v); unpack8(*(const u32x4*)(src + 768 + 32), v + 8);
        float ss = 0.f;
#pragma unroll
        for (int j = 0; j < 16; ++j) ss += k[j] * k[j];
        ss += __shfl_xor(ss, 1); ss += __shfl_xor(ss, 2);
        const float rs = rsqrtf(ss * (1.f / 64.f) + EPS);
        const int pos = (row < TP) ? (row & 8191) : 8192 + ((row - TP) & 7);
        float ko[16];
#pragma unroll
        for (int j = 0; j < 8; ++j) { const float x1 = k[j] * rs * wk[j], x2 = k[8 + j] * rs * wk[8 + j];
            const float c = ropec[pos * 32 + 8 * q4 + j], s = ropes[pos * 32 + 8 * q4 + j];
            ko[j] = x1 * c - x2 * s; ko[8 + j] = x2 * c + x1 * s; }
        bf16* kd = KN + (size_t)row * 768 + gk * 64 + 8 * q4;
        *(u32x4*)kd = pack8(ko); *(u32x4*)(kd + 32) = pack8(ko + 8);
        float* ok = nullptr; float* ov = nullptr;
        if (row < TP) {
            const int b = row >> 13, W = (gi == 0) ? 128 : (gi == 1) ? 512 : 2048;
            const size_t obase = (gi == 0) ? O_KVP1 : (gi == 1) ? O_KVP2 : O_KVP3;
            if (pos >= 8192 - W) { const int jw = pos - (8192 - W); ok = C.out + obase + ((size_t)(b * W + jw) * 2) * 256 + kh * 64 + 8 * q4; ov = ok + 256; }
        } else {
            const int rs_ = row - TP;
            const size_t obase = (gi == 0) ? O_KVS1 : (gi == 1) ? O_KVS2 : O_KVS3;
            ok = C.out + obase + ((size_t)rs_ * 2) * 256 + kh * 64 + 8 * q4; ov = ok + 256;
            float* k2 = KSS + (size_t)rs_ * 768 + gk * 64 + 8 * q4; float* v2 = VSS + (size_t)rs_ * 768 + gk * 64 + 8 * q4;
#pragma unroll
            for (int h2 = 0; h2 < 2; ++h2) {
                *(f32x4*)(k2 + 32 * h2) = (f32x4){ko[8 * h2], ko[8 * h2 + 1], ko[8 * h2 + 2], ko[8 * h2 + 3]}; *(f32x4*)(k2 + 32 * h2 + 4) = (f32x4){ko[8 * h2 + 4], ko[8 * h2 + 5], ko[8 * h2 + 6], ko[8 * h2 + 7]};
                *(f32x4*)(v2 + 32 * h2) = (f32x4){v[8 * h2], v[8 * h2 + 1], v[8 * h2 + 2], v[8 * h2 + 3]}; *(f32x4*)(v2 + 32 * h2 + 4) = (f32x4){v[8 * h2 + 4], v[8 * h2 + 5], v[8 * h2 + 6], v[8 * h2 + 7]}; }
        }
        if (ok != nullptr) {
#pragma unroll
            for (int h2 = 0; h2 < 2; ++h2) {
                *(f32x4*)(ok + 32 * h2) = (f32x4){ko[8 * h2], ko[8 * h2 + 1], ko[8 * h2 + 2], ko[8 * h2 + 3]}; *(f32x4*)(ok + 32 * h2 + 4) = (f32x4){ko[8 * h2 + 4], ko[8 * h2 + 5], ko[8 * h2 + 6], ko[8 * h2 + 7]};
                *(f32x4*)(ov + 32 * h2) = (f32x4){v[8 * h2], v[8 * h2 + 1], v[8 * h2 + 2], v[8 * h2 + 3]}; *(f32x4*)(ov + 32 * h2 + 4) = (f32x4){v[8 * h2 + 4], v[8 * h2 + 5], v[8 * h2 + 6], v[8 * h2 + 7]}; }
        }
    }
    {
        const int gt = C.gw * 64 + lane, ngt = C.ngw * 64;
        for (int e = gt; e < 2 * 12 * 8 * 1024; e += ngt) {
            const int ddc = e & 7, run = (e >> 3) & 1023, bg = e >> 13, gk = bg % 12, b = bg / 12, gi = gk >> 2;
            const int dsh = 2 * gi, d = 1 << dsh, Ld = 8192 >> dsh;
            const int pi0 = run * 8, r = pi0 / Ld, m0 = pi0 % Ld;
            float vv[8][8];
#pragma unroll
            for (int j = 0; j < 8; ++j) { const int tok = r + d * (m0 + j); unpack8(*(const u32x4*)(KVRAW + (size_t)(b * 8192 + tok) * 1536 + 768 + gk * 64 + ddc * 8), vv[j]); }
#pragma unroll
            for (int i = 0; i < 8; ++i) { float t[8];
#pragma unroll
                for (int j = 0; j < 8; ++j) t[j] = vv[j][i];
                *(u32x4*)(VT + ((size_t)(b * 12 + gk) * 64 + ddc * 8 + i) * 8192 + pi0) = pack8(t); }
        }
    }
}

struct AttnCtx { const bf16* Q; const bf16* KN; const bf16* VT; const float* ropec; const float* ropes; const float* qnw; int b, kh, t0, w, fr, fq; float cshift; };

template <int QT0, int QTS, int NQ>
__device__ __forceinline__ void attn_group(const AttnCtx& A, f32x4 (&O)[4][4], float (&lsum)[4], int gi, int dsh, int rres, int kb, int nkk, const int (&mqv)[NQ]) {
    int fr_l = A.fr, fq_l = A.fq; asm volatile("" : "+v"(fr_l), "+v"(fq_l) :: "memory");
    const int fr = fr_l, fq = fq_l, d = 1 << dsh, Ld = 8192 >> dsh;
    const float* ropec = A.ropec; const float* ropes = A.ropes; const float* qnw = A.qnw;
    asm volatile("" : "+s"(ropec), "+s"(ropes), "+s"(qnw));
    bf16x8 qf[NQ][2];
#pragma unroll
    for (int k = 0; k < NQ; ++k) {
        const int qt = QT0 + QTS * k, rep = 2 * (qt >> 1) + (fr >> 3), i = 2 * (fr & 7) + (qt & 1), t = A.t0 + A.w + 8 * i, head = A.kh * 4 + rep;
        const bf16* src = A.Q + (size_t)(A.b * 8192 + t) * 3072 + gi * 1024 + head * 64 + 8 * fq;
        float x[16]; unpack8(*(const u32x4*)src, x); unpack8(*(const u32x4*)(src + 32), x + 8);
        float ss = 0.f;
#pragma unroll
        for (int j = 0; j < 16; ++j) ss += x[j] * x[j];
        ss += __shfl_xor(ss, 16); ss += __shfl_xor(ss, 32);
        const float rs = rsqrtf(ss * (1.f / 64.f) + EPS) ;
        float o1[8], o2[8];
#pragma unroll
        for (int j = 0; j < 8; ++j) { const float x1 = x[j] * rs * qnw[8 * fq + j], x2 = x[8 + j] * rs * qnw[32 + 8 * fq + j];
            const float c = ropec[t * 32 + 8 * fq + j], s = ropes[t * 32 + 8 * fq + j];
            o1[j] = (x1 * c - x2 * s) * 0.125f; o2[j] = (x2 * c + x1 * s) * 0.125f; }
        qf[k][0] = __builtin_bit_cast(bf16x8, pack8(o1)); qf[k][1] = __builtin_bit_cast(bf16x8, pack8(o2));
        __builtin_amdgcn_sched_barrier(0);
    }
    const bf16* kbase = A.KN + (size_t)A.b * 8192 * 768 + gi * 256 + A.kh * 64 + 8 * fq;
    const bf16* vbase = A.VT + ((size_t)(A.b * 12 + gi * 4 + A.kh) * 64 + fr) * 8192 + rres * Ld;
#pragma unroll 1
    for (int kk = 0; kk < nkk; ++kk) {
        bf16x8 kf[2][2];
#pragma unroll
        for (int h2 = 0; h2 < 2; ++h2) { int m = kb + kk * 32 + h2 * 16 + fr; m = m < 0 ? 0 : m; const bf16* p = kbase + (size_t)(rres + d * m) * 768;
            kf[h2][0] = *(const bf16x8*)p; kf[h2][1] = *(const bf16x8*)(p + 32); }
        bf16x8 vf[4];
        { int ma = kb + kk * 32 + 4 * fq, mb = ma + 16; ma = ma < 0 ? 0 : ma; mb = mb < 0 ? 0 : mb;
#pragma unroll
          for (int dt = 0; dt < 4; ++dt) { const bf16* vp = vbase + (size_t)dt * 16 * 8192; const u32x2 lo = *(const u32x2*)(vp + ma), hi = *(const u32x2*)(vp + mb);
              vf[dt] = __builtin_bit_cast(bf16x8, (u32x4){lo.x, lo.y, hi.x, hi.y}); } }
#pragma unroll
        for (int k = 0; k < NQ; ++k) {
            const int qt = QT0 + QTS * k;
            f32x4 s0 = (f32x4){0.f, 0.f, 0.f, 0.f}, s1 = s0;
            s0 = MFMA16(kf[0][0], qf[k][0], s0); s0 = MFMA16(kf[0][1], qf[k][1], s0);
            s1 = MFMA16(kf[1][0], qf[k][0], s1); s1 = MFMA16(kf[1][1], qf[k][1], s1);
            const int mk0 = kb + kk * 32 + 4 * fq, mq = mqv[k];
            float p0[4], p1[4]; float ps = 0.f;
#pragma unroll
            for (int r = 0; r < 4; ++r) {
                const int ka = mk0 + r, kc = mk0 + 16 + r;
                const bool va = (ka >= 0) && (ka <= mq) && (ka >= mq - 128), vc = (kc >= 0) && (kc <= mq) && (kc >= mq - 128);
                p0[r] = va ? exp2f((s0[r] - A.cshift) * 1.4426950408889634f) : 0.f;
                p1[r] = vc ? exp2f((s1[r] - A.cshift) * 1.4426950408889634f) : 0.f;
                ps += p0[r] + p1[r];
            }
            lsum[qt] += ps;
            const bf16x8 pf = __builtin_bit_cast(bf16x8, (u32x4){pk2(p0[0], p0[1]), pk2(p0[2], p0[3]), pk2(p1[0], p1[1]), pk2(p1[2], p1[3])});
#pragma unroll
            for (int dt = 0; dt < 4; ++dt) O[qt][dt] = MFMA16(vf[dt], pf, O[qt][dt]);
        }
    }
}

__device__ __forceinline__ void attn_prompt_task(const Ctx& C, int j, int task) {
    unsigned char* ws = C.ws;
    AttnCtx A;
    A.Q = (const bf16*)(ws + WS_Q); A.KN = (const bf16*)(ws + WS_KN); A.VT = (const bf16*)(ws + WS_VT);
    A.ropec = (const float*)(ws + WS_ROPEC); A.ropes = (const float*)(ws + WS_ROPES); A.qnw = C.in[22] + j * 64;
    A.w = task & 7; const int blk = (task >> 3) & 63; A.kh = (task >> 9) & 3; A.b = task >> 11; A.t0 = blk * 128;
    A.fr = C.lane & 15; A.fq = C.lane >> 4;
    { const float mq = wave_max(fabsf(A.qnw[C.lane])), mk = wave_max(fabsf(C.in[20][C.lane])); A.cshift = 8.f * mq * mk; }
    f32x4 O[4][4]; float lsum[4];
#pragma unroll
    for (int a = 0; a < 4; ++a) { lsum[a] = 0.f;
#pragma unroll
        for (int b = 0; b < 4; ++b) O[a][b] = (f32x4){0.f, 0.f, 0.f, 0.f}; }
    const int fr = A.fr, w = A.w, t0 = A.t0;
    {
        int mq[2];
#pragma unroll
        for (int qt = 0; qt < 2; ++qt) mq[qt] = t0 + w + 8 * (2 * (fr & 7) + (qt & 1));
        attn_group<0, 1, 2>(A, O, lsum, 0, 0, 0, t0 - 128, 8, mq);
        asm volatile("" ::: "memory"); __builtin_amdgcn_sched_barrier(0);
        attn_group<2, 1, 2>(A, O, lsum, 0, 0, 0, t0 - 128, 8, mq);
    }
    asm volatile("" ::: "memory"); __builtin_amdgcn_sched_barrier(0);
    {
        int mq[2];
#pragma unroll
        for (int qt = 0; qt < 2; ++qt) mq[qt] = t0 / 4 + (w >> 2) + 2 * (2 * (fr & 7) + (qt & 1));
        attn_group<0, 1, 2>(A, O, lsum, 1, 2, w & 3, t0 / 4 - 128, 5, mq);
        asm volatile("" ::: "memory"); __builtin_amdgcn_sched_barrier(0);
        attn_group<2, 1, 2>(A, O, lsum, 1, 2, w & 3, t0 / 4 - 128, 5, mq);
    }
    asm volatile("" ::: "memory"); __builtin_amdgcn_sched_barrier(0);
    {
        int mq[2]; mq[0] = t0 / 16 + (fr & 7); mq[1] = mq[0];
        attn_group<0, 2, 2>(A, O, lsum, 2, 4, w, t0 / 16 - 152, 5, mq);
        asm volatile("" ::: "memory"); __builtin_amdgcn_sched_barrier(0);
        attn_group<1, 2, 2>(A, O, lsum, 2, 4, w + 8, t0 / 16 - 152, 5, mq);
    }
    asm volatile("" ::: "memory"); __builtin_amdgcn_sched_barrier(0);
    const bf16* GATE = (const bf16*)(ws + WS_GATE); bf16* OB = (bf16*)(ws + WS_OB);
    int fr_o = A.fr, fq_o = A.fq; asm volatile("" : "+v"(fr_o), "+v"(fq_o) :: "memory");
#pragma unroll
    for (int qt = 0; qt < 4; ++qt) {
        float l = lsum[qt]; l += __shfl_xor(l, 16); l += __shfl_xor(l, 32);
        const float li = 1.f / l;
        const int rep = 2 * (qt >> 1) + (fr_o >> 3), i = 2 * (fr_o & 7) + (qt & 1), t = t0 + w + 8 * i, head = A.kh * 4 + rep;
        const size_t off = (size_t)(A.b * 8192 + t) * 1024 + head * 64 + 4 * fq_o;
#pragma unroll
        for (int dt = 0; dt < 4; ++dt) {
            const u32x2 gr = *(const u32x2*)(GATE + off + dt * 16);
            const float g0 = bflo(gr.x), g1 = bfhi(gr.x), g2 = bflo(gr.y), g3 = bfhi(gr.y);
            u32x2 o; o.x = pk2(O[qt][dt][0] * li * silu_f(g0), O[qt][dt][1] * li * silu_f(g1)); o.y = pk2(O[qt][dt][2] * li * silu_f(g2), O[qt][dt][3] * li * silu_f(g3));
            *(u32x2*)(OB + off + dt * 16) = o;
        }
    }
}

__device__ __forceinline__ void attn_sample_task(const Ctx& C, int j, int task, LAS float* wl) {
    unsigned char* ws = C.ws;
    const int t = task & 7, kh = (task >> 3) & 3, sb = task >> 5, lane = C.lane;
    const int row = TP + sb * 8 + t, pos = 8192 + t;
    const bf16* Q = (const bf16*)(ws + WS_Q); const bf16* GATE = (const bf16*)(ws + WS_GATE); bf16* OB = (bf16*)(ws + WS_OB);
    const float* KSS = (const float*)(ws + WS_KSS); const float* VSS = (const float*)(ws + WS_VSS);
    const float* ropec = (const float*)(ws + WS_ROPEC); const float* ropes = (const float*)(ws + WS_ROPES);
    const float* qnw = C.in[22] + j * 64;
    LAS float* qs = wl;
    LAS float* sc = wl + 768;
    const float cr = ropec[pos * 32 + (lane & 31)], sr = ropes[pos * 32 + (lane & 31)], wq = qnw[lane];
#pragma unroll
    for (int gi = 0; gi < 3; ++gi)
#pragma unroll
        for (int rep = 0; rep < 4; ++rep) {
            const float q = bf1(Q[(size_t)row * 3072 + gi * 1024 + (kh * 4 + rep) * 64 + lane]);
            const float ss = wave_sum(q * q);
            const float qn = q * rsqrtf(ss * (1.f / 64.f) + EPS) * wq;
            const float pr = __shfl_xor(qn, 32);
            const float o = (lane < 32) ? qn * cr - pr * sr : qn * cr + pr * sr;
            qs[(gi * 4 + rep) * 64 + lane] = o * 0.125f;
        }
    asm volatile("s_waitcnt lgkmcnt(0)" ::: "memory");
    const int kq = lane >> 4, c16 = lane & 15;
#pragma unroll 1
    for (int gi = 0; gi < 3; ++gi) {
        const int W = (gi == 0) ? 128 : (gi == 1) ? 512 : 2048, d = 1 << (2 * gi);
        const float* cache = C.in[4 + gi];
        f32x4 q4[4];
#pragma unroll
        for (int rep = 0; rep < 4; ++rep) q4[rep] = *(LAS f32x4*)(qs + (gi * 4 + rep) * 64 + 4 * c16);
#pragma unroll 1
        for (int it0 = 0; it0 < 33; it0 += 11) {
          f32x4 kv[11];
#pragma unroll
          for (int u = 0; u < 11; ++u) {
            int jj = (it0 + u) * 4 + kq; jj = jj <= 128 ? jj : 128;
            const int idx = W + t - jj * d;
            const float* src = (idx >= W) ? KSS + (size_t)(sb * 8 + idx - W) * 768 + gi * 256 + kh * 64 : cache + ((size_t)(sb * W + idx) * 2) * 256 + kh * 64;
            kv[u] = *(const f32x4*)(src + 4 * c16);
          }
#pragma unroll
          for (int u = 0; u < 11; ++u) {
            int jj = (it0 + u) * 4 + kq; const bool ok = jj <= 128; jj = ok ? jj : 128;
            const f32x4 k4 = kv[u];
            float mine = 0.f;
#pragma unroll
            for (int rep = 0; rep < 4; ++rep) {
                float s = (k4[0] * q4[rep][0] + k4[1] * q4[rep][1]) + (k4[2] * q4[rep][2] + k4[3] * q4[rep][3]);
                s += __shfl_xor(s, 1); s += __shfl_xor(s, 2); s += __shfl_xor(s, 4); s += __shfl_xor(s, 8);
                if (c16 == rep) mine = s;
            }
            if (c16 < 4 && ok) sc[(gi * 4 + c16) * 132 + jj] = mine;
          }
        }
    }
    asm volatile("s_waitcnt lgkmcnt(0)" ::: "memory");
    float linv[4];
#pragma unroll
    for (int rep = 0; rep < 4; ++rep) {
        float m = -3.0e38f;
#pragma unroll
        for (int gi = 0; gi < 3; ++gi)
            for (int jj = lane; jj <= 128; jj += 64) m = fmaxf(m, sc[(gi * 4 + rep) * 132 + jj]);
        m = wave_max(m);
        float sum = 0.f;
#pragma unroll
        for (int gi = 0; gi < 3; ++gi)
            for (int jj = lane; jj <= 128; jj += 64) { const float p = __expf(sc[(gi * 4 + rep) * 132 + jj] - m); sc[(gi * 4 + rep) * 132 + jj] = p; sum += p; }
        sum = wave_sum(sum);
        linv[rep] = 1.f / sum;
    }
    asm volatile("s_waitcnt lgkmcnt(0)" ::: "memory");
    f32x4 o[4];
#pragma unroll
    for (int rep = 0; rep < 4; ++rep) o[rep] = (f32x4){0.f, 0.f, 0.f, 0.f};
#pragma unroll 1
    for (int gi = 0; gi < 3; ++gi) {
        const int W = (gi == 0) ? 128 : (gi == 1) ? 512 : 2048, d = 1 << (2 * gi);
        const float* cache = C.in[4 + gi];
#pragma unroll 1
        for (int it0 = 0; it0 < 33; it0 += 11) {
          f32x4 vv[11];
#pragma unroll
          for (int u = 0; u < 11; ++u) {
            int jj = (it0 + u) * 4 + kq; jj = jj <= 128 ? jj : 128;
            const int idx = W + t - jj * d;
            const float* src = (idx >= W) ? VSS + (size_t)(sb * 8 + idx - W) * 768 + gi * 256 + kh * 64 : cache + ((size_t)(sb * W + idx) * 2 + 1) * 256 + kh * 64;
            vv[u] = *(const f32x4*)(src + 4 * c16);
          }
#pragma unroll
          for (int u = 0; u < 11; ++u) {
            int jj = (it0 + u) * 4 + kq; const bool ok = jj <= 128; jj = ok ? jj : 128;
            const f32x4 v4 = vv[u];
#pragma unroll
            for (int rep = 0; rep < 4; ++rep) { const float p = ok ? sc[(gi * 4 + rep) * 132 + jj] : 0.f; o[rep] += v4 * p; }
          }
        }
    }
#pragma unroll
    for (int rep = 0; rep < 4; ++rep)
#pragma unroll
        for (int e = 0; e < 4; ++e) { float v = o[rep][e]; v += __shfl_xor(v, 16); v += __shfl_xor(v, 32); o[rep][e] = v; }
    {
        f32x4 mine = o[0]; float li = linv[0];
#pragma unroll
        for (int rep = 1; rep < 4; ++rep) if (kq == rep) { mine = o[rep]; li = linv[rep]; }
        const size_t off = (size_t)row * 1024 + (kh * 4 + kq) * 64 + 4 * c16;
        const u32x2 gr = *(const u32x2*)(GATE + off);
        u32x2 w; w.x = pk2(mine[0] * li * silu_f(bflo(gr.x)), mine[1] * li * silu_f(bfhi(gr.x))); w.y = pk2(mine[2] * li * silu_f(bflo(gr.y)), mine[3] * li * silu_f(bfhi(gr.y)));
        *(u32x2*)(OB + off) = w;
    }
    asm volatile("s_waitcnt lgkmcnt(0)" ::: "memory");
}

constexpr int N_PHASES = 33;
#ifndef PH_MASK
#define PH_MASK 0xFFFFFFu
#endif
#define PHK(k) (((PH_MASK) >> (k)) & 1u)
#ifndef DUP_MASK
#define DUP_MASK 0ull
#endif
#ifndef MK_LAUNCH_PER_PHASE
#define MK_LAUNCH_PER_PHASE 0
#endif

__device__ __forceinline__ Ctx make_ctx(const Args& args, LAS unsigned char* lds) {
    Ctx C; int t = threadIdx.x; asm volatile("" : "+v"(t));
    int bx = blockIdx.x, G = gridDim.x; asm volatile("" : "+s"(bx), "+s"(G));
    C.lds = lds; C.tid = t; C.lane = t & 63; C.wave = __builtin_amdgcn_readfirstlane(t >> 6);
    C.G = G; C.vcu = (G % 8 == 0) ? (bx % 8) * (G / 8) + bx / 8 : bx;
    C.gw = C.vcu * 8 + C.wave; C.ngw = G * 8;
    C.in = args.in; C.out = args.out; C.ws = args.ws;
    return C;
}
template <class Epi> __device__ __forceinline__ void run_gemm(const Ctx& C, const bf16* A, const bf16* Bt, int N, int K, const Epi& E, int M = TT) {
    asm volatile("" : "+s"(K), "+s"(N), "+s"(M));
    pg8::Gemm g{A, Bt, M, N, K}; pg8::StaticOrder S; S.init(M, N, C.G, (int)blockIdx.x);
    pg8::gemm_phase<Epi, pg8::StaticOrder, true, true>(C.lds, g, S, E);
}

__global__ void __launch_bounds__(512, 2) mk_fwd(Args args) {
    extern __shared__ __attribute__((aligned(16))) unsigned char lds_raw[];
    LAS unsigned char* const ldsb = (LAS unsigned char*)lds_raw;
    for (int u = threadIdx.x; u < (LDS_BYTES - RING_BYTES) / 4; u += 512) ((LAS unsigned*)(ldsb + RING_BYTES))[u] = 0u;
    __syncthreads();
    const int lo = args.ph_lo, hi = args.ph_hi;
    if (hi - lo > 1) (void)xcd_barrier_post((unsigned*)(args.ws + WS_CTL) + CW_BAR, (volatile LAS unsigned*)(ldsb + MISC_OFF) + 8);
    for (int ph = lo; ph < hi; ++ph) {
        bool need_bar = true;
        const int nrep = 1 + (int)((args.dup >> ph) & 1ull);
#pragma unroll 1
        for (int rep = 0; rep < nrep; ++rep) {
        const Ctx C = make_ctx(args, ldsb);
        unsigned char* ws = C.ws;
        float* H = C.out; float* SSQ = (float*)(ws + WS_SSQ);
        bf16* HB0 = (bf16*)(ws + WS_HB); bf16* HB1 = (bf16*)(ws + WS_OB);
        bf16* PBUF[2] = {(bf16*)(ws + WS_PBUFA), (bf16*)(ws + WS_PBUFB)};
        bf16* PP = (bf16*)(ws + WS_PP);
        float* Hw = rep ? (float*)(ws + WS_ZB) : H; bf16* HB0w = rep ? (bf16*)(ws + WS_XT) : HB0; bf16* HB1w = rep ? (bf16*)(ws + WS_XT) : HB1; float* SSQd = SSQ + (size_t)8 * TT;
        if (ph == 0) { if (PHK(0)) {
            const Ctx& Cp = C; p0_prologue(Cp);
            convert_p(Cp, 0, PBUF[0]);  }
        } else if (ph < 19) {
            const int i = (ph - 1) / 9, sub = (ph - 1) % 9;
            if (sub == 0) { if (PHK(1)) {
                EpiSplit<2048, 5120, 5120, 2048, 3072, 3072, true> E{SSQ + (size_t)(2 * i) * TT, (bf16*)(ws + WS_ZB), (bf16*)(ws + WS_XBC), nullptr, (float*)(ws + WS_DTRAW)};
                run_gemm(C, HB1, (const bf16*)(ws + (i ? WS_WIN1 : WS_WIN0)), MINP, 1024, E);  }
            } else if (sub == 1) { if (PHK(2)) {
                const Ctx& Cp = C; p2_conv(Cp, i);
                convert_p(Cp, i + 1, PBUF[(i + 1) & 1]);  }
            } else if (sub == 2) { need_bar = false; if (PHK(3)) {
                const Ctx& Cp = C; LAS float* wl = (LAS float*)(Cp.lds + Cp.wave * 16384);
                for (int task = Cp.gw; task < 1024; task += Cp.ngw) ssd_sample_task(Cp, i, task >> 5, task & 31, wl);  }
            } else if (sub == 3) { if (PHK(14)) {
                const Ctx& Cp = C; for (int task = Cp.ngw - 1 - Cp.gw; task < 4096; task += Cp.ngw) s1_task(Cp, task >> 5, task & 31);  }
            } else if (sub == 4) { if (PHK(4)) {
                const Ctx& Cp = C; s2_scan(Cp, i, rep);
                sample_norm(Cp);  }
            } else if (sub == 5) { if (PHK(5)) {
                const Ctx& Cp = C; for (int unit = Cp.vcu; unit < 512; unit += Cp.G) s3_unit(Cp, i, unit >> 2, unit & 3);  }
            } else if (sub == 6) { need_bar = false; if (PHK(6)) {
                EpiRes<0> E{H, HB0w, rep ? SSQd : SSQ + (size_t)(2 * i + 1) * TT, nullptr, nullptr, Hw};
                run_gemm(C, (const bf16*)(ws + WS_YB), (const bf16*)(ws + (i ? WS_WOUT1 : WS_WOUT0)), 1024, 2048, E, TP);
                side_gemm<0>(C, (const bf16*)(ws + WS_YB), (const bf16*)(ws + (i ? WS_WOUT1 : WS_WOUT0)), 2048, H, Hw, HB0w, E.ssq_out, nullptr, nullptr, nullptr); }
            } else if (sub == 7) { if (PHK(15)) {
                EpiPlain E2{PP, 1024};
                run_gemm(C, PBUF[i & 1], (const bf16*)(ws + WS_WP0 + (size_t)i * 512 * 1024), 1024, 256, E2, TP);
                side_gemm<2>(C, PBUF[i & 1], (const bf16*)(ws + WS_WP0 + (size_t)i * 512 * 1024), 256, nullptr, nullptr, nullptr, nullptr, nullptr, nullptr, PP); }
            } else { if (PHK(7)) {
                EpiRes<1> E{H, HB1w, rep ? SSQd : SSQ + (size_t)(2 * i + 2) * TT, SSQ + (size_t)(2 * i + 1) * TT, PP, Hw};
                run_gemm(C, HB0, (const bf16*)(ws + WS_WG0 + (size_t)i * 2 * MiB), 1024, 1024, E, TP);
                side_gemm<1>(C, HB0, (const bf16*)(ws + WS_WG0 + (size_t)i * 2 * MiB), 1024, H, Hw, HB1w, E.ssq_out, E.ssq_in, PP, nullptr); }
            }
        } else {
            const int j = (ph - 19) / 7, sub = (ph - 19) % 7, l = 2 + j;
            if (sub == 0) {
                if (j == 0) { if (PHK(8)) {
                    EpiSplit<1536, 4608, 5632, 1536, 3072, 1024, false> E{SSQ + (size_t)4 * TT, (bf16*)(ws + WS_KVRAW), (bf16*)(ws + WS_Q), (bf16*)(ws + WS_GATE), nullptr};
                    run_gemm(C, HB1, (const bf16*)(ws + WS_WKVA), 5632, 1024, E);  }
                } else { if (PHK(9)) {
                    EpiSplit<3072, 4096, 4096, 3072, 1024, 1024, false> E{SSQ + (size_t)6 * TT, (bf16*)(ws + WS_Q), (bf16*)(ws + WS_GATE), nullptr, nullptr};
                    run_gemm(C, HB1, (const bf16*)(ws + WS_WAIN1), 4096, 1024, E);  }
                }
            } else if (sub == 1) {
                if (j == 0) { if (PHK(10)) { const Ctx& Cp = C; p9_kvpass(Cp); convert_p(Cp, 3, PBUF[1]);  } } else need_bar = false;
            } else if (sub == 2) { need_bar = false; if (PHK(11)) {
                const Ctx& Cp = C; LAS float* wl = (LAS float*)(Cp.lds + Cp.wave * 16384);
                for (int task = Cp.gw; task < 1024; task += Cp.ngw) attn_sample_task(Cp, j, task, wl);  }
            } else if (sub == 3) { if (PHK(16)) {
                const Ctx& Cp = C; for (int task = Cp.ngw * 2 - 1 - Cp.gw; task >= 0 && task < 4096; task -= Cp.ngw) attn_prompt_task(Cp, j, task);  }
            } else if (sub == 4) { need_bar = false; if (PHK(12)) {
                EpiRes<0> E{H, HB0w, rep ? SSQd : SSQ + (size_t)(2 * l + 1) * TT, nullptr, nullptr, Hw};
                run_gemm(C, (const bf16*)(ws + WS_OB), (const bf16*)(ws + (j ? WS_WAOUT1 : WS_WAOUT0)), 1024, 1024, E, TP);
                side_gemm<0>(C, (const bf16*)(ws + WS_OB), (const bf16*)(ws + (j ? WS_WAOUT1 : WS_WAOUT0)), 1024, H, Hw, HB0w, E.ssq_out, nullptr, nullptr, nullptr); }
            } else if (sub == 5) { if (PHK(15)) {
                EpiPlain E2{PP, 1024};
                run_gemm(C, PBUF[l & 1], (const bf16*)(ws + WS_WP0 + (size_t)l * 512 * 1024), 1024, 256, E2, TP);
                side_gemm<2>(C, PBUF[l & 1], (const bf16*)(ws + WS_WP0 + (size_t)l * 512 * 1024), 256, nullptr, nullptr, nullptr, nullptr, nullptr, nullptr, PP); }
            } else { if (PHK(13)) {
                EpiRes<1> E{H, HB1w, rep ? SSQd : ((l < 3) ? SSQ + (size_t)(2 * l + 2) * TT : nullptr), SSQ + (size_t)(2 * l + 1) * TT, PP, Hw};
                run_gemm(C, HB0, (const bf16*)(ws + WS_WG0 + (size_t)l * 2 * MiB), 1024, 1024, E, TP);
                side_gemm<1>(C, HB0, (const bf16*)(ws + WS_WG0 + (size_t)l * 2 * MiB), 1024, H, Hw, HB1w, E.ssq_out, E.ssq_in, PP, nullptr); }
            }
        }
        }
        if (ph + 1 < hi && need_bar) { XcdBarrier bar; bar.bar = (unsigned*)(args.ws + WS_CTL) + CW_BAR; bar.x = xb_xcc_id(); bar.st = (volatile LAS unsigned*)(ldsb + MISC_OFF) + 8; xcd_barrier(bar); }
    }
}

extern "C" void kernel_launch(void* const* d_in, const int* in_sizes, int n_in, void* d_out, int out_size, void* d_ws, size_t ws_size, hipStream_t stream) {
    static int grid = 0;
    if (grid == 0) {
        int dev = 0, cus = 0;
        if (n_in != 27 || ws_size < WS_END) { fprintf(stderr, "kernel_launch: unexpected n_in %d or ws_size %zu\n", n_in, ws_size); grid = -1; return; }
        if (hipGetDevice(&dev) != hipSuccess || hipDeviceGetAttribute(&cus, hipDeviceAttributeMultiprocessorCount, dev) != hipSuccess) { grid = -1; return; }
        if (hipFuncSetAttribute((const void*)mk_fwd, hipFuncAttributeMaxDynamicSharedMemorySize, LDS_BYTES) != hipSuccess) { grid = -1; return; }
        grid = cus;
    }
    if (grid < 0) return;
    (void)hipMemsetAsync((char*)d_ws + WS_CTL, 0, WS_ZERO_BYTES, stream);
    Args a{};
    for (int i = 0; i < 27; ++i) a.in[i] = (const float*)d_in[i];
    a.out = (float*)d_out; a.ws = (unsigned char*)d_ws; a.dup = (unsigned long long)(DUP_MASK);
#if MK_LAUNCH_PER_PHASE
    for (int ph = 0; ph < N_PHASES; ++ph) { a.ph_lo = ph; a.ph_hi = ph + 1; hipLaunchKernelGGL(mk_fwd, dim3(grid), dim3(512), LDS_BYTES, stream, a); }
#else
    a.ph_lo = 0; a.ph_hi = N_PHASES;
    hipLaunchKernelGGL(mk_fwd, dim3(grid), dim3(512), LDS_BYTES, stream, a);
#endif
}
```

Baseline: 3.090 ms.

## Restructure prompt attention into LDS-staged band phases with split-dilation partials

Prompt dilated attention is rebuilt as two persistent-block phases. Each block stages K/V tiles into swizzled LDS through async global-to-LDS loads with double buffering, and skips fully masked 16x32 sub-tiles. Dilation groups 2 and 3 write partial outputs and row sums to the workspace, and a second phase adds them to group 1 before applying the gate. Separately, the weight-transpose prologue moves to wider 64-column vectorized tiles, and the SSD scan hoists its h-fragment loads and caches dt/acum in LDS. The extra phase, the larger LDS footprint and the partial-sum traffic may cost occupancy and bandwidth. Debug switches in the high bits of dup can duplicate staging, compute, stores and barriers.

```diff
diff --git a/kernel.hip b/kernel.hip
--- a/kernel.hip
+++ b/kernel.hip
@@ -264,7 +264,7 @@
 constexpr int CW_BAR = 4096;
 constexpr int ROPE_ROWS = 8200;
 
-constexpr int RING_BYTES = 143360, MISC_OFF = RING_BYTES + 320, LDS_BYTES = 147456;
+constexpr int RING_BYTES = 151552, MISC_OFF = RING_BYTES + 320, LDS_BYTES = 155648;
 
 struct Args { const float* in[27]; float* out; unsigned char* ws; unsigned long long dup; int ph_lo, ph_hi; };
 
@@ -359,19 +359,24 @@
 
 __device__ __forceinline__ void transpose_item(const float* __restrict__ W, int K, int Nsrc, bf16* __restrict__ WT, int row_off, const float* __restrict__ scale,
                                                LAS float* scr, int kb, int nb, int lane) {
-    const int k0 = 64 * kb, n0 = 32 * nb;
-    const int c = lane & 7;
+    const int k0 = 64 * kb, n0 = 64 * nb;
+    const int c = lane & 7, ns = lane >> 3;
     if (n0 >= Nsrc) {
 #pragma unroll
-        for (int j = 0; j < 4; ++j) { const int n = (lane >> 3) + 8 * j; *(u32x4*)(WT + (size_t)(row_off + n0 + n) * K + k0 + 8 * c) = (u32x4){0u, 0u, 0u, 0u}; }
+        for (int j = 0; j < 8; ++j) { const int n = ns + 8 * j; *(u32x4*)(WT + (size_t)(row_off + n0 + n) * K + k0 + 8 * c) = (u32x4){0u, 0u, 0u, 0u}; }
         return;
     }
-#pragma unroll 8
-    for (int i = 0; i < 32; ++i) { const int kk = 2 * i + (lane >> 5); float v = W[(size_t)(k0 + kk) * Nsrc + n0 + (lane & 31)]; if (scale) v *= scale[k0 + kk]; scr[kk * 33 + (lane & 31)] = v; }
+    const int r4 = lane >> 4, c16 = lane & 15;
+    f32x4 v[16];
+#pragma unroll
+    for (int i = 0; i < 16; ++i) { v[i] = (f32x4){0.f, 0.f, 0.f, 0.f}; if (n0 + 4 * c16 < Nsrc) v[i] = *(const f32x4*)(W + (size_t)(k0 + 4 * i + r4) * Nsrc + n0 + 4 * c16); }
+#pragma unroll
+    for (int i = 0; i < 16; ++i) { const int kk = 4 * i + r4; const float sc = scale ? scale[k0 + kk] : 1.f; LAS float* d = scr + kk * 65 + 4 * c16;
+        d[0] = v[i][0] * sc; d[1] = v[i][1] * sc; d[2] = v[i][2] * sc; d[3] = v[i][3] * sc; }
     asm volatile("s_waitcnt lgkmcnt(0)" ::: "memory");
 #pragma unroll
-    for (int j = 0; j < 4; ++j) { const int n = (lane >> 3) + 8 * j; const LAS float* s = scr + (8 * c) * 33 + n;
-        u32x4 o; o.x = pk2(s[0 * 33], s[1 * 33]); o.y = pk2(s[2 * 33], s[3 * 33]); o.z = pk2(s[4 * 33], s[5 * 33]); o.w = pk2(s[6 * 33], s[7 * 33]);
+    for (int j = 0; j < 8; ++j) { const int n = ns + 8 * j; const LAS float* s = scr + (8 * c) * 65 + n;
+        u32x4 o; o.x = pk2(s[0 * 65], s[1 * 65]); o.y = pk2(s[2 * 65], s[3 * 65]); o.z = pk2(s[4 * 65], s[5 * 65]); o.w = pk2(s[6 * 65], s[7 * 65]);
         *(u32x4*)(WT + (size_t)(row_off + n0 + n) * K + k0 + 8 * c) = o; }
     asm volatile("s_waitcnt lgkmcnt(0)" ::: "memory");
 }
@@ -379,7 +384,7 @@
 struct WJob { const float* W; const float* scale; bf16* WT; int K, Nsrc, Ndst, row_off; };
 
 __device__ __forceinline__ void p0_prologue(const Ctx& C) {
-    LAS float* scr = (LAS float*)(C.lds + C.wave * 16384);
+    LAS float* scr = (LAS float*)(C.lds + C.wave * 17408);
     unsigned char* ws = C.ws;
 #pragma unroll 1
     for (int job = 0; job < 20; ++job) {
@@ -393,7 +398,7 @@
         else if (job < 13) { const int i = job - 9; J = {C.in[25] + (size_t)i * 1024 * 1024, C.in[26] + i * 1024, (bf16*)(ws + WS_WG0 + (size_t)i * 2 * MiB), 1024, 1024, 1024, 0}; }
         else if (job < 17) { const int i = job - 13; J = {C.in[24] + (size_t)i * 256 * 1024, nullptr, (bf16*)(ws + WS_WP0 + (size_t)i * 512 * 1024), 256, 1024, 1024, 0}; }
         else break;
-        const int nblk = J.Ndst / 32, nitems = (J.K / 64) * nblk;
+        const int nblk = J.Ndst / 64, nitems = (J.K / 64) * nblk;
         for (int it = C.gw; it < nitems; it += C.ngw) transpose_item(J.W, J.K, J.Nsrc, J.WT, J.row_off, J.scale, scr, it / nblk, it % nblk, C.lane);
     }
     {
@@ -711,6 +716,7 @@
 
 constexpr int S3_LD = 136;
 constexpr int S3_CS = 0, S3_CB = 128 * S3_LD * 2, S3_BS = 2 * 128 * S3_LD * 2;
+constexpr int S3_DA = 69632 + 66560;
 constexpr int S3_YLD = 520;
 __device__ __forceinline__ void s3_unit(const Ctx& C, int layer, int cidx, int g) {
     unsigned char* ws = C.ws;
@@ -745,26 +751,32 @@
     const float* dtc = (const float*)(ws + WS_DTC) + (size_t)(cidx * 32 + head) * 128;
     const float* acu = (const float*)(ws + WS_ACU) + (size_t)(cidx * 32 + head) * 128;
     const float Dh = C.in[15][layer * 32 + head];
+    LAS float* dtl = (LAS float*)(C.lds + S3_DA) + w * 256; LAS float* acl = dtl + 128;
+    { const f32x2 d2 = *(const f32x2*)(dtc + 2 * lane), a2 = *(const f32x2*)(acu + 2 * lane); *(LAS f32x2*)(dtl + 2 * lane) = d2; *(LAS f32x2*)(acl + 2 * lane) = a2; }
+    asm volatile("s_waitcnt lgkmcnt(0)" ::: "memory");
 #pragma unroll 1
     for (int half = 0; half < 2; ++half) {
+        bf16x8 hf[4][4];
+#pragma unroll
+        for (int ks = 0; ks < 4; ++ks)
+#pragma unroll
+            for (int pt = 0; pt < 4; ++pt) hf[ks][pt] = *(const bf16x8*)(hin + (size_t)(pt * 16 + fr) * 128 + ks * 32 + 8 * fq);
         f32x4 acc[4][4];
 #pragma unroll
         for (int a = 0; a < 4; ++a)
 #pragma unroll
             for (int b = 0; b < 4; ++b) acc[a][b] = (f32x4){0.f, 0.f, 0.f, 0.f};
-#pragma unroll 1
+#pragma unroll
         for (int ks = 0; ks < 4; ++ks) {
-            bf16x8 hf[4];
-#pragma unroll
-            for (int pt = 0; pt < 4; ++pt) hf[pt] = *(const bf16x8*)(hin + (size_t)(pt * 16 + fr) * 128 + ks * 32 + 8 * fq);
 #pragma unroll
             for (int lt = 0; lt < 4; ++lt) { const bf16x8 cf = *(LAS bf16x8*)(Cs + ((4 * half + lt) * 16 + fr) * S3_LD + ks * 32 + 8 * fq);
 #pragma unroll
-                for (int pt = 0; pt < 4; ++pt) acc[lt][pt] = MFMA16(hf[pt], cf, acc[lt][pt]); }
+                for (int pt = 0; pt < 4; ++pt) acc[lt][pt] = MFMA16(hf[ks][pt], cf, acc[lt][pt]); }
+            __builtin_amdgcn_sched_barrier(0);
         }
         float al[4];
 #pragma unroll
-        for (int lt = 0; lt < 4; ++lt) { al[lt] = acu[(4 * half + lt) * 16 + fr]; const float e = __expf(al[lt]);
+        for (int lt = 0; lt < 4; ++lt) { al[lt] = acl[(4 * half + lt) * 16 + fr]; const float e = __expf(al[lt]);
 #pragma unroll
             for (int pt = 0; pt < 4; ++pt) acc[lt][pt] *= e; }
 #pragma unroll 1
@@ -774,7 +786,7 @@
 #pragma unroll
             for (int pt = 0; pt < 4; ++pt) xf[pt] = *(const bf16x8*)(xt + (size_t)(pt * 16 + fr) * 128 + s0);
             float ds[8], as[8];
-            { const f32x4 d0 = *(const f32x4*)(dtc + s0), d1 = *(const f32x4*)(dtc + s0 + 4), a0 = *(const f32x4*)(acu + s0), a1 = *(const f32x4*)(acu + s0 + 4);
+            { const f32x4 d0 = *(LAS f32x4*)(dtl + s0), d1 = *(LAS f32x4*)(dtl + s0 + 4), a0 = *(LAS f32x4*)(acl + s0), a1 = *(LAS f32x4*)(acl + s0 + 4);
 #pragma unroll
               for (int j = 0; j < 4; ++j) { ds[j] = d0[j]; ds[4 + j] = d1[j]; as[j] = a0[j]; as[4 + j] = a1[j]; } }
 #pragma unroll
@@ -943,125 +955,146 @@
     }
 }
 
-struct AttnCtx { const bf16* Q; const bf16* KN; const bf16* VT; const float* ropec; const float* ropes; const float* qnw; int b, kh, t0, w, fr, fq; float cshift; };
-
-template <int QT0, int QTS, int NQ>
-__device__ __forceinline__ void attn_group(const AttnCtx& A, f32x4 (&O)[4][4], float (&lsum)[4], int gi, int dsh, int rres, int kb, int nkk, const int (&mqv)[NQ]) {
-    int fr_l = A.fr, fq_l = A.fq; asm volatile("" : "+v"(fr_l), "+v"(fq_l) :: "memory");
-    const int fr = fr_l, fq = fq_l, d = 1 << dsh, Ld = 8192 >> dsh;
-    const float* ropec = A.ropec; const float* ropes = A.ropes; const float* qnw = A.qnw;
-    asm volatile("" : "+s"(ropec), "+s"(ropes), "+s"(qnw));
-    bf16x8 qf[NQ][2];
-#pragma unroll
-    for (int k = 0; k < NQ; ++k) {
-        const int qt = QT0 + QTS * k, rep = 2 * (qt >> 1) + (fr >> 3), i = 2 * (fr & 7) + (qt & 1), t = A.t0 + A.w + 8 * i, head = A.kh * 4 + rep;
-        const bf16* src = A.Q + (size_t)(A.b * 8192 + t) * 3072 + gi * 1024 + head * 64 + 8 * fq;
-        float x[16]; unpack8(*(const u32x4*)src, x); unpack8(*(const u32x4*)(src + 32), x + 8);
-        float ss = 0.f;
-#pragma unroll
-        for (int j = 0; j < 16; ++j) ss += x[j] * x[j];
-        ss += __shfl_xor(ss, 16); ss += __shfl_xor(ss, 32);
-        const float rs = rsqrtf(ss * (1.f / 64.f) + EPS) ;
-        float o1[8], o2[8];
-#pragma unroll
-        for (int j = 0; j < 8; ++j) { const float x1 = x[j] * rs * qnw[8 * fq + j], x2 = x[8 + j] * rs * qnw[32 + 8 * fq + j];
-            const float c = ropec[t * 32 + 8 * fq + j], s = ropes[t * 32 + 8 * fq + j];
-            o1[j] = (x1 * c - x2 * s) * 0.125f; o2[j] = (x2 * c + x1 * s) * 0.125f; }
-        qf[k][0] = __builtin_bit_cast(bf16x8, pack8(o1)); qf[k][1] = __builtin_bit_cast(bf16x8, pack8(o2));
-        __builtin_amdgcn_sched_barrier(0);
-    }
-    const bf16* kbase = A.KN + (size_t)A.b * 8192 * 768 + gi * 256 + A.kh * 64 + 8 * fq;
-    const bf16* vbase = A.VT + ((size_t)(A.b * 12 + gi * 4 + A.kh) * 64 + fr) * 8192 + rres * Ld;
-#pragma unroll 1
-    for (int kk = 0; kk < nkk; ++kk) {
-        bf16x8 kf[2][2];
-#pragma unroll
-        for (int h2 = 0; h2 < 2; ++h2) { int m = kb + kk * 32 + h2 * 16 + fr; m = m < 0 ? 0 : m; const bf16* p = kbase + (size_t)(rres + d * m) * 768;
-            kf[h2][0] = *(const bf16x8*)p; kf[h2][1] = *(const bf16x8*)(p + 32); }
-        bf16x8 vf[4];
-        { int ma = kb + kk * 32 + 4 * fq, mb = ma + 16; ma = ma < 0 ? 0 : ma; mb = mb < 0 ? 0 : mb;
-#pragma unroll
-          for (int dt = 0; dt < 4; ++dt) { const bf16* vp = vbase + (size_t)dt * 16 * 8192; const u32x2 lo = *(const u32x2*)(vp + ma), hi = *(const u32x2*)(vp + mb);
-              vf[dt] = __builtin_bit_cast(bf16x8, (u32x4){lo.x, lo.y, hi.x, hi.y}); } }
-#pragma unroll
-        for (int k = 0; k < NQ; ++k) {
-            const int qt = QT0 + QTS * k;
-            f32x4 s0 = (f32x4){0.f, 0.f, 0.f, 0.f}, s1 = s0;
-            s0 = MFMA16(kf[0][0], qf[k][0], s0); s0 = MFMA16(kf[0][1], qf[k][1], s0);
-            s1 = MFMA16(kf[1][0], qf[k][0], s1); s1 = MFMA16(kf[1][1], qf[k][1], s1);
-            const int mk0 = kb + kk * 32 + 4 * fq, mq = mqv[k];
-            float p0[4], p1[4]; float ps = 0.f;
-#pragma unroll
-            for (int r = 0; r < 4; ++r) {
-                const int ka = mk0 + r, kc = mk0 + 16 + r;
-                const bool va = (ka >= 0) && (ka <= mq) && (ka >= mq - 128), vc = (kc >= 0) && (kc <= mq) && (kc >= mq - 128);
-                p0[r] = va ? exp2f((s0[r] - A.cshift) * 1.4426950408889634f) : 0.f;
-                p1[r] = vc ? exp2f((s1[r] - A.cshift) * 1.4426950408889634f) : 0.f;
-                ps += p0[r] + p1[r];
-            }
-            lsum[qt] += ps;
-            const bf16x8 pf = __builtin_bit_cast(bf16x8, (u32x4){pk2(p0[0], p0[1]), pk2(p0[2], p0[3]), pk2(p1[0], p1[1]), pk2(p1[2], p1[3])});
-#pragma unroll
-            for (int dt = 0; dt < 4; ++dt) O[qt][dt] = MFMA16(vf[dt], pf, O[qt][dt]);
-        }
-    }
-}
-
-__device__ __forceinline__ void attn_prompt_task(const Ctx& C, int j, int task) {
+constexpr size_t WS_PART = WS_XT;
+constexpr size_t WS_LPART = WS_ZB + 33 * MiB;
+__device__ __forceinline__ void attn_unit_decode(int gi, int x, int& b, int& kh, int& r, int& M0) {
+    b = x >> 8; kh = (x >> 6) & 3; const int rb = x & 63, bpr = 64 >> (2 * gi);
+    r = rb / bpr; M0 = (rb % bpr) * 128;
+}
+__device__ __forceinline__ void attn_stage(const Ctx& C, int gi, int x, LAS unsigned char* buf) {
+    int b, kh, r, M0; attn_unit_decode(gi, x, b, kh, r, M0);
+    const int dsh = 2 * gi, d = 1 << dsh, Ld = 8192 >> dsh, tid = C.tid;
+    const bf16* kbase = (const bf16*)(C.ws + WS_KN) + (size_t)b * 8192 * 768 + gi * 256 + kh * 64;
+    const bf16* vbase = (const bf16*)(C.ws + WS_VT) + ((size_t)(b * 12 + gi * 4 + kh) * 64) * 8192 + r * Ld;
+    const unsigned wbase = (unsigned)(tid & ~63) * 16u;
+#pragma unroll
+    for (int i = 0; i < 4; ++i) { const int id = i * 512 + tid, row = id >> 3, c = id & 7; int m = M0 - 128 + row; m = m < 0 ? 0 : m;
+        __builtin_amdgcn_global_load_lds((const unsigned*)(kbase + (size_t)(r + d * m) * 768 + ((c ^ ((row >> 1) & 7)) * 8)), (LAS unsigned*)(buf + i * 8192 + wbase), 16, 0, 0); }
+#pragma unroll
+    for (int i = 0; i < 4; ++i) { const int id = i * 512 + tid, row = id >> 5, c = id & 31; int p0 = M0 - 128 + ((c ^ (row & 15)) * 8); p0 = p0 < 0 ? 0 : p0;
+        __builtin_amdgcn_global_load_lds((const unsigned*)(vbase + (size_t)row * 8192 + p0), (LAS unsigned*)(buf + 32768 + i * 8192 + wbase), 16, 0, 0); }
+}
+
+template <int GI0>
+__device__ __forceinline__ void attn_band_phase(const Ctx& C, int j, unsigned pf_) {
     unsigned char* ws = C.ws;
-    AttnCtx A;
-    A.Q = (const bf16*)(ws + WS_Q); A.KN = (const bf16*)(ws + WS_KN); A.VT = (const bf16*)(ws + WS_VT);
-    A.ropec = (const float*)(ws + WS_ROPEC); A.ropes = (const float*)(ws + WS_ROPES); A.qnw = C.in[22] + j * 64;
-    A.w = task & 7; const int blk = (task >> 3) & 63; A.kh = (task >> 9) & 3; A.b = task >> 11; A.t0 = blk * 128;
-    A.fr = C.lane & 15; A.fq = C.lane >> 4;
-    { const float mq = wave_max(fabsf(A.qnw[C.lane])), mk = wave_max(fabsf(C.in[20][C.lane])); A.cshift = 8.f * mq * mk; }
-    f32x4 O[4][4]; float lsum[4];
-#pragma unroll
-    for (int a = 0; a < 4; ++a) { lsum[a] = 0.f;
-#pragma unroll
-        for (int b = 0; b < 4; ++b) O[a][b] = (f32x4){0.f, 0.f, 0.f, 0.f}; }
-    const int fr = A.fr, w = A.w, t0 = A.t0;
-    {
-        int mq[2];
-#pragma unroll
-        for (int qt = 0; qt < 2; ++qt) mq[qt] = t0 + w + 8 * (2 * (fr & 7) + (qt & 1));
-        attn_group<0, 1, 2>(A, O, lsum, 0, 0, 0, t0 - 128, 8, mq);
-        asm volatile("" ::: "memory"); __builtin_amdgcn_sched_barrier(0);
-        attn_group<2, 1, 2>(A, O, lsum, 0, 0, 0, t0 - 128, 8, mq);
-    }
-    asm volatile("" ::: "memory"); __builtin_amdgcn_sched_barrier(0);
-    {
-        int mq[2];
-#pragma unroll
-        for (int qt = 0; qt < 2; ++qt) mq[qt] = t0 / 4 + (w >> 2) + 2 * (2 * (fr & 7) + (qt & 1));
-        attn_group<0, 1, 2>(A, O, lsum, 1, 2, w & 3, t0 / 4 - 128, 5, mq);
-        asm volatile("" ::: "memory"); __builtin_amdgcn_sched_barrier(0);
-        attn_group<2, 1, 2>(A, O, lsum, 1, 2, w & 3, t0 / 4 - 128, 5, mq);
-    }
-    asm volatile("" ::: "memory"); __builtin_amdgcn_sched_barrier(0);
-    {
-        int mq[2]; mq[0] = t0 / 16 + (fr & 7); mq[1] = mq[0];
-        attn_group<0, 2, 2>(A, O, lsum, 2, 4, w, t0 / 16 - 152, 5, mq);
-        asm volatile("" ::: "memory"); __builtin_amdgcn_sched_barrier(0);
-        attn_group<1, 2, 2>(A, O, lsum, 2, 4, w + 8, t0 / 16 - 152, 5, mq);
-    }
-    asm volatile("" ::: "memory"); __builtin_amdgcn_sched_barrier(0);
-    const bf16* GATE = (const bf16*)(ws + WS_GATE); bf16* OB = (bf16*)(ws + WS_OB);
-    int fr_o = A.fr, fq_o = A.fq; asm volatile("" : "+v"(fr_o), "+v"(fq_o) :: "memory");
-#pragma unroll
-    for (int qt = 0; qt < 4; ++qt) {
-        float l = lsum[qt]; l += __shfl_xor(l, 16); l += __shfl_xor(l, 32);
-        const float li = 1.f / l;
-        const int rep = 2 * (qt >> 1) + (fr_o >> 3), i = 2 * (fr_o & 7) + (qt & 1), t = t0 + w + 8 * i, head = A.kh * 4 + rep;
-        const size_t off = (size_t)(A.b * 8192 + t) * 1024 + head * 64 + 4 * fq_o;
-#pragma unroll
-        for (int dt = 0; dt < 4; ++dt) {
-            const u32x2 gr = *(const u32x2*)(GATE + off + dt * 16);
-            const float g0 = bflo(gr.x), g1 = bfhi(gr.x), g2 = bflo(gr.y), g3 = bfhi(gr.y);
-            u32x2 o; o.x = pk2(O[qt][dt][0] * li * silu_f(g0), O[qt][dt][1] * li * silu_f(g1)); o.y = pk2(O[qt][dt][2] * li * silu_f(g2), O[qt][dt][3] * li * silu_f(g3));
-            *(u32x2*)(OB + off + dt * 16) = o;
-        }
-    }
+    const int NU = GI0 ? 1024 : 512;
+    const bf16* Q = (const bf16*)(ws + WS_Q); const bf16* GATE = (const bf16*)(ws + WS_GATE); bf16* OB = (bf16*)(ws + WS_OB);
+    bf16* PART = (bf16*)(ws + WS_PART); float* LPART = (float*)(ws + WS_LPART);
+    const float* ropec = (const float*)(ws + WS_ROPEC); const float* ropes = (const float*)(ws + WS_ROPES); const float* qnw = C.in[22] + j * 64;
+    const int lane = C.lane, w = C.wave, fr = lane & 15, fq = lane >> 4, rep = w & 3, half = w >> 2;
+    float cshift; { const float mq = wave_max(fabsf(qnw[lane])), mk = wave_max(fabsf(C.in[20][lane])); cshift = 8.f * mq * mk * 1.4426950408889634f; }
+    __syncthreads();
+    int u = C.vcu, bsel = 0;
+    if (u < NU) attn_stage(C, GI0 ? 1 + (u >> 9) : 0, u & 511, C.lds);
+#pragma unroll 1
+    for (; u < NU; u += C.G, bsel ^= 1) {
+        const int gi = GI0 ? 1 + (u >> 9) : 0; int b, kh, r, M0; attn_unit_decode(gi, u & 511, b, kh, r, M0);
+        const int dsh = 2 * gi, d = 1 << dsh, head = kh * 4 + rep;
+        LAS unsigned char* Kl = C.lds + bsel * 65536; LAS unsigned char* Vl = Kl + 32768;
+        asm volatile("s_waitcnt vmcnt(0)" ::: "memory");
+        __syncthreads();
+        if (u + C.G < NU) attn_stage(C, GI0 ? 1 + ((u + C.G) >> 9) : 0, (u + C.G) & 511, C.lds + (bsel ^ 1) * 65536);
+        if ((pf_ & 1u) && u + C.G < NU) attn_stage(C, GI0 ? 1 + ((u + C.G) >> 9) : 0, (u + C.G) & 511, C.lds + (bsel ^ 1) * 65536);
+        {
+            bf16x8 qf[4][2];
+#pragma unroll
+            for (int qt = 0; qt < 4; ++qt) {
+                const int t = r + d * (M0 + half * 64 + qt * 16 + fr);
+                const bf16* src = Q + (size_t)(b * 8192 + t) * 3072 + gi * 1024 + head * 64 + 8 * fq;
+                float x[16]; unpack8(*(const u32x4*)src, x); unpack8(*(const u32x4*)(src + 32), x + 8);
+                float ss = 0.f;
+#pragma unroll
+                for (int e = 0; e < 16; ++e) ss += x[e] * x[e];
+                ss += __shfl_xor(ss, 16); ss += __shfl_xor(ss, 32);
+                const float rs = rsqrtf(ss * (1.f / 64.f) + EPS);
+                float o1[8], o2[8];
+#pragma unroll
+                for (int e = 0; e < 8; ++e) { const float x1 = x[e] * rs * qnw[8 * fq + e], x2 = x[8 + e] * rs * qnw[32 + 8 * fq + e];
+                    const float c = ropec[t * 32 + 8 * fq + e], s = ropes[t * 32 + 8 * fq + e];
+                    o1[e] = (x1 * c - x2 * s) * (0.125f * 1.4426950408889634f); o2[e] = (x2 * c + x1 * s) * (0.125f * 1.4426950408889634f); }
+                qf[qt][0] = __builtin_bit_cast(bf16x8, pack8(o1)); qf[qt][1] = __builtin_bit_cast(bf16x8, pack8(o2));
+                __builtin_amdgcn_sched_barrier(0);
+            }
+            f32x4 O[4][4]; float lsum[4];
+#pragma unroll 1
+            for (int rc = 0; rc < 1 + (int)((pf_ >> 1) & 1u); ++rc) {
+#pragma unroll
+            for (int a = 0; a < 4; ++a) { lsum[a] = 0.f;
+#pragma unroll
+                for (int c = 0; c < 4; ++c) O[a][c] = (f32x4){0.f, 0.f, 0.f, 0.f}; }
+            const int Q0 = M0 + half * 64;
+#pragma unroll 1
+            for (int sk = 0; sk < 6; ++sk) {
+                const int Rb = half * 64 + sk * 32, klo = M0 - 128 + Rb;
+                bf16x8 kf[2][2], vf[4];
+#pragma unroll
+                for (int t16 = 0; t16 < 2; ++t16) { const int row = Rb + t16 * 16 + fr; const int sw = (fr >> 1) & 7;
+                    kf[t16][0] = *(LAS bf16x8*)(Kl + row * 128 + ((fq ^ sw) * 16)); kf[t16][1] = *(LAS bf16x8*)(Kl + row * 128 + (((fq + 4) ^ sw) * 16)); }
+#pragma unroll
+                for (int dt = 0; dt < 4; ++dt) { const int row = dt * 16 + fr, ch = (Rb >> 3) + (fq >> 1);
+                    const u32x2 lo = *(LAS u32x2*)(Vl + row * 512 + ((ch ^ fr) * 16) + (fq & 1) * 8), hi = *(LAS u32x2*)(Vl + row * 512 + (((ch + 2) ^ fr) * 16) + (fq & 1) * 8);
+                    vf[dt] = __builtin_bit_cast(bf16x8, (u32x4){lo.x, lo.y, hi.x, hi.y}); }
+#pragma unroll
+                for (int qt = 0; qt < 4; ++qt) {
+                    const int qlo = Q0 + qt * 16;
+                    if (klo > qlo + 15 || klo + 31 < qlo - 128 || klo + 31 < 0) continue;
+                    const bool full = (klo + 31 <= qlo) && (klo >= qlo + 15 - 128) && (klo >= 0);
+                    const int mq = qlo + fr, lo_k = (mq - 128) > 0 ? (mq - 128) : 0;
+                    f32x4 s0 = (f32x4){0.f, 0.f, 0.f, 0.f}, s1 = s0;
+                    s0 = MFMA16(kf[0][0], qf[qt][0], s0); s1 = MFMA16(kf[1][0], qf[qt][0], s1);
+                    s0 = MFMA16(kf[0][1], qf[qt][1], s0); s1 = MFMA16(kf[1][1], qf[qt][1], s1);
+                    float p0[4], p1[4];
+#pragma unroll
+                    for (int e = 0; e < 4; ++e) { p0[e] = __builtin_amdgcn_exp2f(s0[e] - cshift); p1[e] = __builtin_amdgcn_exp2f(s1[e] - cshift); }
+                    if (!full) {
+#pragma unroll
+                        for (int e = 0; e < 4; ++e) { const int ka = klo + 4 * fq + e, kc = ka + 16;
+                            p0[e] = (ka >= lo_k && ka <= mq) ? p0[e] : 0.f; p1[e] = (kc >= lo_k && kc <= mq) ? p1[e] : 0.f; }
+                    }
+                    lsum[qt] += ((p0[0] + p0[1]) + (p0[2] + p0[3])) + ((p1[0] + p1[1]) + (p1[2] + p1[3]));
+                    const bf16x8 pf = __builtin_bit_cast(bf16x8, (u32x4){pk2(p0[0], p0[1]), pk2(p0[2], p0[3]), pk2(p1[0], p1[1]), pk2(p1[2], p1[3])});
+#pragma unroll
+                    for (int dt = 0; dt < 4; ++dt) O[qt][dt] = MFMA16(vf[dt], pf, O[qt][dt]);
+                }
+            }
+            }
+            __syncthreads();
+            LAS unsigned char* Ow = Kl + w * 8192; LAS float* lw = (LAS float*)(C.lds + 131072) + w * 64;
+#pragma unroll
+            for (int qt = 0; qt < 4; ++qt) {
+                float l = lsum[qt]; l += __shfl_xor(l, 16); l += __shfl_xor(l, 32);
+                if (fq == 0) lw[qt * 16 + fr] = l;
+                const int row = qt * 16 + fr;
+#pragma unroll
+                for (int dt = 0; dt < 4; ++dt) { u32x2 o; o.x = pk2(O[qt][dt][0], O[qt][dt][1]); o.y = pk2(O[qt][dt][2], O[qt][dt][3]);
+                    *(LAS u32x2*)(Ow + row * 128 + (((dt * 2 + (fq >> 1)) ^ (fr & 7)) * 16) + (fq & 1) * 8) = o; }
+            }
+            asm volatile("s_waitcnt lgkmcnt(0)" ::: "memory");
+#pragma unroll 1
+            for (int re = 0; re < 1 + (int)((pf_ >> 2) & 1u); ++re)
+#pragma unroll
+            for (int i = 0; i < 8; ++i) {
+                const int row = i * 8 + (lane >> 3), c = lane & 7;
+                const u32x4 ov = *(LAS u32x4*)(Ow + row * 128 + ((c ^ (row & 7)) * 16));
+                const int t = r + d * (M0 + half * 64 + row);
+                const size_t tok = (size_t)(b * 8192 + t), off = tok * 1024 + head * 64 + c * 8;
+                if (GI0) {
+                    *(u32x4*)(PART + (size_t)(gi - 1) * TP * 1024 + off) = ov;
+                    if (c == 0) LPART[(size_t)(gi - 1) * TP * 16 + tok * 16 + head] = lw[row];
+                } else {
+                    const u32x4 a1 = *(const u32x4*)(PART + off), a2 = *(const u32x4*)(PART + (size_t)TP * 1024 + off), gr = *(const u32x4*)(GATE + off);
+                    const float li = 1.f / (lw[row] + LPART[tok * 16 + head] + LPART[(size_t)TP * 16 + tok * 16 + head]);
+                    float o8[8], x1[8], x2[8], g8[8]; unpack8(ov, o8); unpack8(a1, x1); unpack8(a2, x2); unpack8(gr, g8);
+#pragma unroll
+                    for (int e = 0; e < 8; ++e) o8[e] = (o8[e] + x1[e] + x2[e]) * li * silu_f(g8[e]);
+                    *(u32x4*)(OB + off) = pack8(o8);
+                }
+            }
+        }
+    }
+    asm volatile("s_waitcnt vmcnt(0)" ::: "memory");
+    __syncthreads();
 }
 
 __device__ __forceinline__ void attn_sample_task(const Ctx& C, int j, int task, LAS float* wl) {
@@ -1179,7 +1212,7 @@
     asm volatile("s_waitcnt lgkmcnt(0)" ::: "memory");
 }
 
-constexpr int N_PHASES = 33;
+constexpr int N_PHASES = 35;
 #ifndef PH_MASK
 #define PH_MASK 0xFFFFFFu
 #endif
@@ -1260,7 +1293,7 @@
                 side_gemm<1>(C, HB0, (const bf16*)(ws + WS_WG0 + (size_t)i * 2 * MiB), 1024, H, Hw, HB1w, E.ssq_out, E.ssq_in, PP, nullptr); }
             }
         } else {
-            const int j = (ph - 19) / 7, sub = (ph - 19) % 7, l = 2 + j;
+            const int j = (ph - 19) / 8, sub = (ph - 19) % 8, l = 2 + j;
             if (sub == 0) {
                 if (j == 0) { if (PHK(8)) {
                     EpiSplit<1536, 4608, 5632, 1536, 3072, 1024, false> E{SSQ + (size_t)4 * TT, (bf16*)(ws + WS_KVRAW), (bf16*)(ws + WS_Q), (bf16*)(ws + WS_GATE), nullptr};
@@ -1275,12 +1308,14 @@
                 const Ctx& Cp = C; LAS float* wl = (LAS float*)(Cp.lds + Cp.wave * 16384);
                 for (int task = Cp.gw; task < 1024; task += Cp.ngw) attn_sample_task(Cp, j, task, wl);  }
             } else if (sub == 3) { if (PHK(16)) {
-                const Ctx& Cp = C; for (int task = Cp.ngw * 2 - 1 - Cp.gw; task >= 0 && task < 4096; task -= Cp.ngw) attn_prompt_task(Cp, j, task);  }
-            } else if (sub == 4) { need_bar = false; if (PHK(12)) {
+                const Ctx& Cp = C; attn_band_phase<1>(Cp, j, (unsigned)(args.dup >> 60) & 7u); }
+            } else if (sub == 4) { if (PHK(17)) {
+                const Ctx& Cp = C; attn_band_phase<0>(Cp, j, (unsigned)(args.dup >> 60) & 7u); }
+            } else if (sub == 5) { need_bar = false; if (PHK(12)) {
                 EpiRes<0> E{H, HB0w, rep ? SSQd : SSQ + (size_t)(2 * l + 1) * TT, nullptr, nullptr, Hw};
                 run_gemm(C, (const bf16*)(ws + WS_OB), (const bf16*)(ws + (j ? WS_WAOUT1 : WS_WAOUT0)), 1024, 1024, E, TP);
                 side_gemm<0>(C, (const bf16*)(ws + WS_OB), (const bf16*)(ws + (j ? WS_WAOUT1 : WS_WAOUT0)), 1024, H, Hw, HB0w, E.ssq_out, nullptr, nullptr, nullptr); }
-            } else if (sub == 5) { if (PHK(15)) {
+            } else if (sub == 6) { if (PHK(15)) {
                 EpiPlain E2{PP, 1024};
                 run_gemm(C, PBUF[l & 1], (const bf16*)(ws + WS_WP0 + (size_t)l * 512 * 1024), 1024, 256, E2, TP);
                 side_gemm<2>(C, PBUF[l & 1], (const bf16*)(ws + WS_WP0 + (size_t)l * 512 * 1024), 256, nullptr, nullptr, nullptr, nullptr, nullptr, nullptr, PP); }
@@ -1291,7 +1326,7 @@
             }
         }
         }
-        if (ph + 1 < hi && need_bar) { XcdBarrier bar; bar.bar = (unsigned*)(args.ws + WS_CTL) + CW_BAR; bar.x = xb_xcc_id(); bar.st = (volatile LAS unsigned*)(ldsb + MISC_OFF) + 8; xcd_barrier(bar); }
+        if (ph + 1 < hi && need_bar) { XcdBarrier bar; bar.bar = (unsigned*)(args.ws + WS_CTL) + CW_BAR; bar.x = xb_xcc_id(); bar.st = (volatile LAS unsigned*)(ldsb + MISC_OFF) + 8; xcd_barrier(bar); if (args.dup >> 63) xcd_barrier(bar); }
     }
 }
 
```

Measured after the change: 2.654 ms. 1.16x faster.
